# Kernel tuning notes

Measured on AMD Instinct MI355X. Metric: run time of the kernel, lower is better.

Reference implementation:

```python
"""Interleaved hybrid decoder trunk: forgetting attention (FoX) and stick-breaking attention.

Layer i uses token mixer (i mod 2): even layers = FoX forgetting attention, odd layers =
stick-breaking attention. Each layer is one Mamba-style widened mixer sub-layer:
  h = x @ W_in                      -> [q | k | v | z (| forget logits)]
  o = mixer(q, k, v (, log f))       (causal, swept in 128-query blocks)
  y = (o * silu(z)) @ W_out
  x = LayerNorm(alpha * x + y)       (DeepNorm post-norm)
No positional encoding anywhere; position information comes from the FoX decay and the
stick-breaking ordering.

Inputs:
  x          (BATCH, SEQ, D_MODEL)
  fox_w_in   (N_FOX, D_MODEL, 4*D_INNER + N_HEADS)
  fox_b_f    (N_FOX, N_HEADS)
  fox_w_out  (N_FOX, D_INNER, D_MODEL)
  sb_w_in    (N_SB, D_MODEL, 4*D_INNER)
  sb_w_out   (N_SB, D_INNER, D_MODEL)
  ln_g, ln_b (DEPTH, D_MODEL)
Output: (BATCH, SEQ, D_MODEL)
"""
import jax, jax.numpy as jnp
from jax import lax

D_MODEL = 1024
BATCH = 8
SEQ = 4096
DEPTH = 4

N_HEADS = 16
HEAD_DIM = 128
D_INNER = N_HEADS * HEAD_DIM
Q_BLOCK = 128
N_MIXERS = 2
LN_EPS = 1e-5
DEEPNORM_ALPHA = (2 * DEPTH) ** 0.25
DEEPNORM_BETA = (8 * DEPTH) ** -0.25
FOX_COLS = 4 * D_INNER + N_HEADS
SB_COLS = 4 * D_INNER
N_FOX = (DEPTH + 1) // 2
N_SB = DEPTH // 2


def _to_blocks(t):
    b, s = t.shape[:2]
    t = t.reshape((b, s // Q_BLOCK, Q_BLOCK) + t.shape[2:])
    return jnp.moveaxis(t, 1, 0)


def _from_blocks(t):
    nb, b, qb = t.shape[:3]
    return jnp.moveaxis(t, 0, 1).reshape(b, nb * qb, -1)


def forgetting_attention(q, k, v, log_f):
    """FoX: softmax(q.k/sqrt(d) + sum_{s<j<=t} log f_j), causal s<=t.
    q, k, v: (B, S, H, dh) f32; log_f: (B, S, H) f32."""
    s = q.shape[1]
    scale = HEAD_DIM ** -0.5
    cum = jnp.cumsum(log_f, axis=1)
    cum_k = jnp.transpose(cum, (0, 2, 1))
    k_pos = jnp.arange(s)

    def one_block(args):
        q_blk, c_blk, blk = args
        q_pos = blk * Q_BLOCK + jnp.arange(Q_BLOCK)
        logits = jnp.einsum('bqhd,bkhd->bhqk', q_blk, k) * scale
        logits = logits + jnp.transpose(c_blk, (0, 2, 1))[..., None] - cum_k[:, :, None, :]
        causal = k_pos[None, :] <= q_pos[:, None]
        logits = jnp.where(causal, logits, -jnp.inf)
        p = jax.nn.softmax(logits, axis=-1)
        return jnp.einsum('bhqk,bkhd->bqhd', p, v)

    nb = s // Q_BLOCK
    out = lax.map(one_block, (_to_blocks(q), _to_blocks(cum), jnp.arange(nb)))
    return _from_blocks(out)


def stick_breaking_attention(q, k, v):
    """Stick-breaking: beta = sigmoid(q.k/sqrt(d)); A[t,s] = beta[t,s] prod_{s<j<t}(1-beta[t,j]),
    strictly causal (s<t), no normalisation. q, k, v: (B, S, H, dh) f32."""
    s = q.shape[1]
    scale = HEAD_DIM ** -0.5
    k_pos = jnp.arange(s)

    def one_block(args):
        q_blk, blk = args
        q_pos = blk * Q_BLOCK + jnp.arange(Q_BLOCK)
        z = jnp.einsum('bqhd,bkhd->bhqk', q_blk, k) * scale
        strict = k_pos[None, :] < q_pos[:, None]
        log_one_minus = jnp.where(strict, jax.nn.log_sigmoid(-z), 0.0)
        remain = lax.cumsum(log_one_minus, axis=3, reverse=True) - log_one_minus
        weights = jnp.where(strict, jnp.exp(jax.nn.log_sigmoid(z) + remain), 0.0)
        return jnp.einsum('bhqk,bkhd->bqhd', weights, v)

    nb = s // Q_BLOCK
    out = lax.map(one_block, (_to_blocks(q), jnp.arange(nb)))
    return _from_blocks(out)


def _layer_norm(x, g, b):
    xf = x.astype(jnp.float32)
    mu = jnp.mean(xf, axis=-1, keepdims=True)
    var = jnp.mean(jnp.square(xf - mu), axis=-1, keepdims=True)
    y = (xf - mu) * lax.rsqrt(var + LN_EPS) * g.astype(jnp.float32) + b.astype(jnp.float32)
    return y.astype(x.dtype)


def setup_inputs(seed: int = 0) -> dict:
    key = jax.random.key(seed)
    ks = jax.random.split(key, 8)
    x = jax.random.normal(ks[0], (BATCH, SEQ, D_MODEL), jnp.float32)

    fox_scale = jnp.ones((FOX_COLS,), jnp.float32).at[2 * D_INNER:3 * D_INNER].set(DEEPNORM_BETA)
    sb_scale = jnp.ones((SB_COLS,), jnp.float32).at[2 * D_INNER:3 * D_INNER].set(DEEPNORM_BETA)
    fox_w_in = jax.random.normal(ks[1], (N_FOX, D_MODEL, FOX_COLS), jnp.float32) * (D_MODEL ** -0.5) * fox_scale
    sb_w_in = jax.random.normal(ks[2], (N_SB, D_MODEL, SB_COLS), jnp.float32) * (D_MODEL ** -0.5) * sb_scale
    fox_b_f = jax.random.uniform(ks[3], (N_FOX, N_HEADS), jnp.float32, minval=1.0, maxval=4.0)
    out_std = (D_INNER ** -0.5) * DEEPNORM_BETA
    fox_w_out = jax.random.normal(ks[4], (N_FOX, D_INNER, D_MODEL), jnp.float32) * out_std
    sb_w_out = jax.random.normal(ks[5], (N_SB, D_INNER, D_MODEL), jnp.float32) * out_std
    ln_g = 1.0 + 0.02 * jax.random.normal(ks[6], (DEPTH, D_MODEL), jnp.float32)
    ln_b = 0.02 * jax.random.normal(ks[7], (DEPTH, D_MODEL), jnp.float32)
    return {"x": x, "fox_w_in": fox_w_in, "fox_b_f": fox_b_f, "fox_w_out": fox_w_out,
            "sb_w_in": sb_w_in, "sb_w_out": sb_w_out, "ln_g": ln_g, "ln_b": ln_b}


def reference(x, fox_w_in, fox_b_f, fox_w_out, sb_w_in, sb_w_out, ln_g, ln_b):
    b, s, _ = x.shape
    for layer in range(DEPTH):
        slot = layer // N_MIXERS
        use_fox = (layer % N_MIXERS) == 0
        w_in = fox_w_in[slot] if use_fox else sb_w_in[slot]
        w_out = fox_w_out[slot] if use_fox else sb_w_out[slot]

        h = x @ w_in
        q = h[..., 0 * D_INNER:1 * D_INNER].reshape(b, s, N_HEADS, HEAD_DIM).astype(jnp.float32)
        k = h[..., 1 * D_INNER:2 * D_INNER].reshape(b, s, N_HEADS, HEAD_DIM).astype(jnp.float32)
        v = h[..., 2 * D_INNER:3 * D_INNER].reshape(b, s, N_HEADS, HEAD_DIM).astype(jnp.float32)
        z = h[..., 3 * D_INNER:4 * D_INNER]

        if use_fox:
            f_logit = h[..., 4 * D_INNER:].astype(jnp.float32)
            log_f = jax.nn.log_sigmoid(f_logit + fox_b_f[slot].astype(jnp.float32))
            o = forgetting_attention(q, k, v, log_f)
        else:
            o = stick_breaking_attention(q, k, v)

        y = (o.astype(x.dtype) * jax.nn.silu(z)) @ w_out
        x = _layer_norm(DEEPNORM_ALPHA * x + y, ln_g[layer], ln_b[layer])
    return x
```

## Files before the change

kernel.hip:

```cpp
#include <hip/hip_runtime.h>
#include <hip/hip_cooperative_groups.h>
#include <cstdio>
#include <cstdint>
namespace cg = cooperative_groups;
__device__ __forceinline__ int otid() { int t = threadIdx.x; asm volatile("" : "+v"(t)); return t; }
__device__ __forceinline__ int obid() { int t = blockIdx.x; asm volatile("" : "+s"(t)); return t; }
__device__ __forceinline__ int ogrid() { int t = gridDim.x; asm volatile("" : "+s"(t)); return t; }
namespace pg8 {
#define PG8_LAS __attribute__((address_space(3)))
typedef unsigned short bf16_t;
typedef short bf16x8 __attribute__((ext_vector_type(8)));
typedef float f32x4 __attribute__((ext_vector_type(4)));
typedef unsigned u32x4 __attribute__((ext_vector_type(4)));
constexpr int BM = 256, BK = 64, HALF = 128, HTB = HALF * BK * 2  , STAGE_BYTES = 8 * HTB, NXCD = 8, WGM = 8;

__host__ __device__ __forceinline__ int lds_byte(int r, int c) { const int st = (r >> 4) * 2 + (c >> 5), rr = r & 15, cc = c & 31, ob = rr * 64 + cc * 2; return st * 1024 + (ob ^ (((ob >> 9) & 1) << 5)); }
__host__ __device__ __forceinline__ void stage_rc(int b, int& R, int& C) { const int st = b / 1024, sb = b % 1024, swz = sb ^ (((sb >> 9) & 1) << 5); R = (st >> 1) * 16 + swz / 64; C = (st & 1) * 32 + (swz % 64) / 2; }
__host__ __device__ __forceinline__ int perm32(int rho) { const int n = rho >> 4, i = rho & 15; return 8 * (i >> 2) + 4 * n + (i & 3); }

struct Unit { int pm, pn; };
struct Gemm { const bf16_t* A; const bf16_t* Bt; int M, N, K; };

struct StaticOrder {
    int nM, nN, nwg, G, c;
    __host__ __device__ void init(int M, int N, int G_, int c_) { nM = M / BM; nN = N / BM; nwg = nM * nN; G = G_; c = c_; }
    __host__ __device__ bool next(int i, Unit& u) const {
        const long L = (long)i * G + c; if (L >= nwg) return false;
        int wgid = (int)L; { const int q = nwg / NXCD, r = nwg % NXCD, xcd = wgid % NXCD, off = wgid / NXCD; wgid = (xcd < r ? xcd * (q + 1) : r * (q + 1) + (xcd - r) * q) + off; }
        const int nig = WGM * nN, gid = wgid / nig, fm = gid * WGM, gsz = (nM - fm) < WGM ? (nM - fm) : WGM;
        u.pm = fm + ((wgid % nig) % gsz); u.pn = (wgid % nig) / gsz; return true;
    }
    __device__ __forceinline__ void a_ready(const Unit&) const {}
    __device__ __forceinline__ void done(const Unit&) const {}
};

__device__ __forceinline__ unsigned cvt_pk_bf16(float lo, float hi) { unsigned r; asm volatile("v_cvt_pk_bf16_f32 %0, %1, %2" : "=v"(r) : "v"(lo), "v"(hi)); return r; }
struct EpiQKVZ {
    static constexpr bool PERM = true, AFTER_DRAIN = false;
    bf16_t* O; size_t wstride; float qscale;
    __device__ __forceinline__ void operator()(const f32x4 (&acc)[2][2][4][2], const Unit& u, int wr, int wc, int fr, int fq) const {
        const int row0 = u.pm * BM + wr * 64 + fr; const int colt = u.pn * BM; const int which = colt >> 11; const int head0 = (colt & 2047) >> 7;
        const int d0 = wc * 32 + 8 * fq; bf16_t* base = O + (size_t)which * wstride;
#pragma unroll
        for (int ai = 0; ai < 2; ++ai)
#pragma unroll
            for (int m = 0; m < 4; ++m) { const int r = row0 + ai * HALF + m * 16; const int b = r >> 12, s = r & 4095;
#pragma unroll
                for (int bj = 0; bj < 2; ++bj) { bf16_t* ptr = base + ((size_t)((b * 16 + head0 + bj) * 4096 + s)) * 128 + d0;
                    f32x4 v0 = acc[ai][bj][m][0], v1 = acc[ai][bj][m][1];
                    if (which == 0) { v0 = v0 * qscale; v1 = v1 * qscale; }
                    if (which == 3) {
#pragma unroll
                        for (int j = 0; j < 4; ++j) { v0[j] = v0[j] * __builtin_amdgcn_rcpf(1.0f + __builtin_amdgcn_exp2f(-1.4426950408889634f * v0[j]));
                                                      v1[j] = v1[j] * __builtin_amdgcn_rcpf(1.0f + __builtin_amdgcn_exp2f(-1.4426950408889634f * v1[j])); } }
                    u32x4 w; w.x = cvt_pk_bf16(v0[0], v0[1]); w.y = cvt_pk_bf16(v0[2], v0[3]); w.z = cvt_pk_bf16(v1[0], v1[1]); w.w = cvt_pk_bf16(v1[2], v1[3]);
                    *(u32x4*)ptr = w; } }
    }
};
struct EpiRes {
    static constexpr bool PERM = false, AFTER_DRAIN = false;
    const float* xres; float* out; float alpha;
    __device__ __forceinline__ void operator()(const f32x4 (&acc)[2][2][4][2], const Unit& u, int wr, int wc, int fr, int fq) const {
        const int row0 = u.pm * BM + wr * 64 + fr; const int col0 = u.pn * BM + wc * 32 + 4 * fq;
#pragma unroll
        for (int ai = 0; ai < 2; ++ai)
#pragma unroll
            for (int m = 0; m < 4; ++m) { const size_t ro = (size_t)(row0 + ai * HALF + m * 16) * 1024;
#pragma unroll
                for (int bj = 0; bj < 2; ++bj)
#pragma unroll
                    for (int n = 0; n < 2; ++n) { const size_t o = ro + col0 + bj * HALF + 16 * n;
                        const f32x4 xr = *(const f32x4*)(xres + o); *(f32x4*)(out + o) = xr * alpha + acc[ai][bj][m][n]; } }
    }
};

template <class Epi, class Sched, bool ALIGN_EPI = false, bool SP2 = false>
__device__ __forceinline__ void gemm_phase(PG8_LAS unsigned char* lds, const Gemm g, const Sched& S, const Epi& E) {
    const int tid = otid(), wid = __builtin_amdgcn_readfirstlane(tid >> 6), lane = tid & 63, wr = wid >> 2, wc = wid & 3, fr = lane & 15, fq = lane >> 4;
    const int K = g.K, nt = K / BK;
    unsigned voffA[2], voffB[2];
#pragma unroll
    for (int i = 0; i < 2; ++i) { int R, C; stage_rc(tid * 16 + i * 8192, R, C); const int Rb = Epi::PERM ? ((R & ~31) + perm32(R & 31)) : R;
        voffA[i] = (unsigned)(R * K + C) * 2u; voffB[i] = (unsigned)(Rb * K + C) * 2u; }
    const size_t kstep = (size_t)(BK * 2);
    const size_t hstep = (size_t)HALF * K * 2;
    const size_t tstep = 2 * hstep;
    const unsigned ldsw = (unsigned)wid * 1024u;
    const int aoff = lds_byte(wr * 64 + fr, fq * 8), boff = lds_byte(wc * 32 + fr, fq * 8);
#define PG8_SA(b, h) (((b) * 2 + (h)) * HTB)
#define PG8_SB(b, h) ((4 + (b) * 2 + (h)) * HTB)
#define PG8_STAGE(bufoff, gbase, voff) do { _Pragma("unroll") for (int _i = 0; _i < 2; ++_i) \
        __builtin_amdgcn_global_load_lds((const unsigned*)((const char*)(gbase) + (voff)[_i]), (PG8_LAS unsigned*)(lds + (bufoff) + ldsw + _i * 8192), 16, 0, 0); } while (0)
#define PG8_LDA(dst, b, h) do { _Pragma("unroll") for (int m = 0; m < 4; ++m) _Pragma("unroll") for (int k = 0; k < 2; ++k) dst[m][k] = *(const PG8_LAS bf16x8*)(lds + PG8_SA(b, h) + aoff + m * 2048 + k * 1024); } while (0)
#define PG8_LDB(dst, b, h) do { _Pragma("unroll") for (int n = 0; n < 2; ++n) _Pragma("unroll") for (int k = 0; k < 2; ++k) dst[n][k] = *(const PG8_LAS bf16x8*)(lds + PG8_SB(b, h) + boff + n * 2048 + k * 1024); } while (0)
#define PG8_MMA(ai, bj, At, Bt) do { __builtin_amdgcn_s_setprio(1); _Pragma("unroll") for (int m = 0; m < 4; ++m) _Pragma("unroll") for (int n = 0; n < 2; ++n) _Pragma("unroll") for (int k = 0; k < 2; ++k) \
        acc[ai][bj][m][n] = __builtin_amdgcn_mfma_f32_16x16x32_bf16(Bt[n][k], At[m][k], acc[ai][bj][m][n], 0, 0, 0); __builtin_amdgcn_s_setprio(0); } while (0)
#define PG8_WAIT_V(n) asm volatile("s_waitcnt vmcnt(" #n ")" ::: "memory")
#define PG8_WAIT_L(n) asm volatile("s_waitcnt lgkmcnt(" #n ")" ::: "memory")
#define PG8_BAR __builtin_amdgcn_s_barrier()
#define PG8_SCHED __builtin_amdgcn_sched_barrier(0)
    Unit cur, nxt; int ui = 0;
    if (!S.next(0, cur)) return;
    f32x4 acc[2][2][4][2];
#pragma unroll
    for (int a = 0; a < 2; ++a)
#pragma unroll
        for (int b = 0; b < 2; ++b)
#pragma unroll
            for (int m = 0; m < 4; ++m)
#pragma unroll
                for (int n = 0; n < 2; ++n) acc[a][b][m][n] = (f32x4){0.f, 0.f, 0.f, 0.f};
    bf16x8 At[4][2], B0[2][2], B1[2][2];
    const char* cA = (const char*)g.A + (size_t)cur.pm * tstep; const char* cB = (const char*)g.Bt + (size_t)cur.pn * tstep;
    S.a_ready(cur);
    if constexpr (SP2) {
        PG8_STAGE(PG8_SB(0, 0), cB, voffB); PG8_STAGE(PG8_SB(0, 1), cB + hstep, voffB); PG8_STAGE(PG8_SA(0, 0), cA, voffA); PG8_STAGE(PG8_SA(0, 1), cA + hstep, voffA);
        if (wr == 1) PG8_BAR;
        PG8_WAIT_V(2); PG8_BAR;
        PG8_STAGE(PG8_SB(1, 0), cB + kstep, voffB); PG8_STAGE(PG8_SA(1, 0), cA + kstep, voffA); PG8_STAGE(PG8_SB(1, 1), cB + hstep + kstep, voffB);
        PG8_WAIT_V(6); PG8_BAR;
    } else {
        PG8_STAGE(PG8_SB(0, 0), cB, voffB); PG8_STAGE(PG8_SA(0, 0), cA, voffA); PG8_STAGE(PG8_SB(0, 1), cB + hstep, voffB); PG8_STAGE(PG8_SA(0, 1), cA + hstep, voffA);
        if (wr == 1) PG8_BAR;
        PG8_WAIT_V(4); PG8_BAR;
        PG8_STAGE(PG8_SB(1, 0), cB + kstep, voffB); PG8_STAGE(PG8_SA(1, 0), cA + kstep, voffA); PG8_STAGE(PG8_SB(1, 1), cB + hstep + kstep, voffB);
        PG8_WAIT_V(6); PG8_BAR;
    }
    for (;;) {
        const bool has_next = S.next(ui + 1, nxt);
        const char* nA = has_next ? (const char*)g.A + (size_t)nxt.pm * tstep : cA; const char* nB = has_next ? (const char*)g.Bt + (size_t)nxt.pn * tstep : cB;
        for (int t = 0; t < nt; t += 2) {
            const bool last = (t == nt - 2);
            const char* a1 = cA + (size_t)(t + 1) * kstep;
            const char* a2 = last ? nA : cA + (size_t)(t + 2) * kstep; const char* b2 = last ? nB : cB + (size_t)(t + 2) * kstep;
            const char* a3 = a2 + kstep; const char* b3 = b2 + kstep;
            if (last && has_next) S.a_ready(nxt);
            if constexpr (SP2) {
            PG8_LDB(B0, 0, 0); PG8_LDB(B1, 0, 1); PG8_SCHED; PG8_LDA(At, 0, 0); PG8_STAGE(PG8_SA(1, 1), a1 + hstep, voffA);
            PG8_WAIT_V(8); PG8_WAIT_L(0); PG8_BAR; PG8_MMA(0, 0, At, B0); PG8_MMA(0, 1, At, B1); PG8_BAR; PG8_SCHED;
            PG8_LDA(At, 0, 1); PG8_STAGE(PG8_SB(0, 0), b2, voffB); PG8_STAGE(PG8_SB(0, 1), b2 + hstep, voffB); PG8_STAGE(PG8_SA(0, 0), a2, voffA);
            PG8_WAIT_V(8); PG8_WAIT_L(0); PG8_BAR; PG8_MMA(1, 0, At, B0); PG8_MMA(1, 1, At, B1); PG8_BAR; PG8_SCHED;
            PG8_LDB(B0, 1, 0); PG8_LDB(B1, 1, 1); PG8_SCHED; PG8_LDA(At, 1, 0); PG8_STAGE(PG8_SA(0, 1), a2 + hstep, voffA);
            PG8_WAIT_V(8); PG8_WAIT_L(0); PG8_BAR; PG8_MMA(0, 0, At, B0); PG8_MMA(0, 1, At, B1); PG8_BAR; PG8_SCHED;
            PG8_LDA(At, 1, 1); PG8_STAGE(PG8_SB(1, 0), b3, voffB); PG8_STAGE(PG8_SB(1, 1), b3 + hstep, voffB); PG8_STAGE(PG8_SA(1, 0), a3, voffA);
            PG8_WAIT_V(8); PG8_WAIT_L(0); PG8_BAR; PG8_MMA(1, 0, At, B0); PG8_MMA(1, 1, At, B1); PG8_BAR; PG8_SCHED;
            } else {
            PG8_LDB(B0, 0, 0); PG8_SCHED; PG8_LDA(At, 0, 0); PG8_STAGE(PG8_SA(1, 1), a1 + hstep, voffA);
            PG8_WAIT_L(8); PG8_BAR; PG8_WAIT_L(0); PG8_MMA(0, 0, At, B0); PG8_BAR; PG8_SCHED;
            PG8_LDB(B1, 0, 1); PG8_STAGE(PG8_SB(0, 0), b2, voffB);
            PG8_BAR; PG8_WAIT_L(0); PG8_MMA(0, 1, At, B1); PG8_BAR;
            PG8_LDA(At, 0, 1); PG8_STAGE(PG8_SA(0, 0), a2, voffA);
            PG8_BAR; PG8_WAIT_L(0); PG8_MMA(1, 0, At, B0); PG8_BAR; PG8_SCHED;
            PG8_STAGE(PG8_SB(0, 1), b2 + hstep, voffB);
            PG8_WAIT_V(6); PG8_BAR; PG8_MMA(1, 1, At, B1); PG8_BAR;
            PG8_LDB(B0, 1, 0); PG8_SCHED; PG8_LDA(At, 1, 0); PG8_STAGE(PG8_SA(0, 1), a2 + hstep, voffA);
            PG8_WAIT_L(8); PG8_BAR; PG8_WAIT_L(0); PG8_MMA(0, 0, At, B0); PG8_BAR; PG8_SCHED;
            PG8_LDB(B1, 1, 1); PG8_STAGE(PG8_SB(1, 0), b3, voffB);
            PG8_BAR; PG8_WAIT_L(0); PG8_MMA(0, 1, At, B1); PG8_BAR;
            PG8_LDA(At, 1, 1); PG8_STAGE(PG8_SA(1, 0), a3, voffA);
            PG8_BAR; PG8_WAIT_L(0); PG8_MMA(1, 0, At, B0); PG8_BAR; PG8_SCHED;
            PG8_STAGE(PG8_SB(1, 1), b3 + hstep, voffB);
            PG8_WAIT_V(6); PG8_BAR; PG8_MMA(1, 1, At, B1); PG8_BAR;
            }
        }
        if constexpr (ALIGN_EPI) { if (wr == 0) PG8_BAR; }
        if constexpr (!Epi::AFTER_DRAIN) { E(acc, cur, wr, wc, fr, fq); S.done(cur); }
        if (!has_next) break;
#pragma unroll
        for (int a = 0; a < 2; ++a)
#pragma unroll
            for (int b = 0; b < 2; ++b)
#pragma unroll
                for (int m = 0; m < 4; ++m)
#pragma unroll
                    for (int n = 0; n < 2; ++n) acc[a][b][m][n] = (f32x4){0.f, 0.f, 0.f, 0.f};
        cur = nxt; cA = nA; cB = nB; ++ui;
        if constexpr (ALIGN_EPI) { if (wr == 1) PG8_BAR; }
    }
    PG8_WAIT_V(0);
    if constexpr (!ALIGN_EPI) { if (wr == 0) PG8_BAR; }
    PG8_BAR;
    if constexpr (Epi::AFTER_DRAIN) { E.fused(acc, cur, wr, wc, fr, fq, lds, wid, lane); S.done(cur); }
#undef PG8_SA
#undef PG8_SB
#undef PG8_STAGE
#undef PG8_LDA
#undef PG8_LDB
#undef PG8_MMA
#undef PG8_WAIT_V
#undef PG8_WAIT_L
#undef PG8_BAR
#undef PG8_SCHED
}
}
namespace att {
constexpr int D = 128, NW = 8, QBLK = 32, KVBLK = 64, QB = NW * QBLK, SEQ = 4096, GP = 2048  ;
constexpr int SHM_V = KVBLK * D * 2, SHM_K = KVBLK * D * 2;
constexpr int LDS_WS = 2 * SHM_V + 2 * SHM_K, LDS_BIAS = LDS_WS + NW * 64 * 4, LDS_FLAGS = LDS_BIAS + SEQ * 4, LDS_BYTES = LDS_FLAGS + 64;
typedef unsigned short bf16;
typedef short bf16x8 __attribute__((ext_vector_type(8)));
typedef short s16x4 __attribute__((ext_vector_type(4)));
typedef float f32x16 __attribute__((ext_vector_type(16)));
typedef float f32x4 __attribute__((ext_vector_type(4)));
typedef unsigned u32x4 __attribute__((ext_vector_type(4)));
typedef unsigned u32x2 __attribute__((ext_vector_type(2)));
#define KSWZ(row, colB) ((row) * 256 + ((colB) ^ (((row) & 7) << 4)))
#define SBAR() __builtin_amdgcn_sched_barrier(0)
__device__ __forceinline__ int v_st(int k, int c) { const int kk = (k & ~0xC) | ((k & 4) << 1) | ((k & 8) >> 1); return ((kk >> 3) * 4 + (c >> 5)) * 512 + ((kk & 7) * 32 + (c & 31)) * 2; }
__device__ __forceinline__ int v_rd_base(int lane) { return ((lane & 3) << 3) | (((lane >> 2) & 3) << 6) | (((lane >> 4) & 1) << 5) | (((lane >> 5) & 1) << 8); }
constexpr int v_rd_off(int d0, int ks, int half) { return d0 * 512 + ks * 4096 + half * 2048; }
__device__ __forceinline__ int crow(int r, int hi) { return (r & 3) + 8 * (r >> 2) + 4 * hi; }
__device__ __forceinline__ unsigned cvtpk(float lo, float hi) { unsigned r; asm volatile("v_cvt_pk_bf16_f32 %0, %1, %2" : "=v"(r) : "v"(lo), "v"(hi)); return r; }
__device__ __forceinline__ bf16x8 ld8(const bf16* p) { return *reinterpret_cast<const bf16x8*>(p); }
__device__ __forceinline__ float bf2f(bf16 v) { return __uint_as_float((unsigned)v << 16); }
__device__ __forceinline__ int key_of_slot(int sr) { return ((sr >> 2) & 1) * 32 + (sr & 3) + ((sr >> 3) << 2); }
__device__ __forceinline__ void mask_tile(f32x16& p0, f32x16& p1, int dq) {
    const float NEG = -__builtin_inff();
#pragma unroll
    for (int r = 0; r < 16; ++r) { if (r > dq) p0[r] = NEG; if (r + 16 > dq) p1[r] = NEG; }
}
constexpr float THR2 = 11.5f;
__device__ __forceinline__ void partialSM(f32x16& p0, f32x16& p1, float& m_reg, float& mn, float& alpha) {
    float pmax = p0[0];
#pragma unroll
    for (int r = 1; r < 16; ++r) pmax = fmaxf(pmax, p0[r]);
#pragma unroll
    for (int r = 0; r < 16; ++r) pmax = fmaxf(pmax, p1[r]);
    { auto rr = __builtin_amdgcn_permlane32_swap(__float_as_uint(pmax), __float_as_uint(pmax), false, false);
      pmax = fmaxf(__uint_as_float(rr[0]), __uint_as_float(rr[1])); }
    if (__builtin_expect(__all((pmax - m_reg) <= THR2), 1)) { mn = m_reg; alpha = 1.f; }
    else { mn = fmaxf(m_reg, pmax); alpha = __builtin_amdgcn_exp2f(m_reg - mn); m_reg = mn; }
#pragma unroll
    for (int r = 0; r < 16; ++r) p0[r] = p0[r] - mn;
#pragma unroll
    for (int r = 0; r < 16; ++r) p1[r] = p1[r] - mn;
#pragma unroll
    for (int r = 0; r < 16; ++r) p0[r] = __builtin_amdgcn_exp2f(p0[r]);
}
#define PK4(P, B_, OUT) do { unsigned a0 = cvtpk(P[B_+0], P[B_+1]), a1 = cvtpk(P[B_+2], P[B_+3]);                          \
        unsigned b0 = cvtpk(P[B_+4], P[B_+5]), b1 = cvtpk(P[B_+6], P[B_+7]);                                             \
        auto r0 = __builtin_amdgcn_permlane32_swap(a0, b0, false, false); auto r1 = __builtin_amdgcn_permlane32_swap(a1, b1, false, false); \
        u32x4 w = {r0[0], r1[0], r0[1], r1[1]}; OUT = *reinterpret_cast<bf16x8*>(&w); } while (0)
__device__ __forceinline__ void finishSM(f32x16& p0, f32x16& p1, float alpha, float& l_reg, bf16x8& pa0, bf16x8& pa1, bf16x8& pa2, bf16x8& pa3) {
#pragma unroll
    for (int r = 0; r < 16; ++r) p1[r] = __builtin_amdgcn_exp2f(p1[r]);
    float ps = 0;
#pragma unroll
    for (int r = 0; r < 16; ++r) ps += p0[r];
#pragma unroll
    for (int r = 0; r < 16; ++r) ps += p1[r];
    { auto rr = __builtin_amdgcn_permlane32_swap(__float_as_uint(ps), __float_as_uint(ps), false, false);
      ps = __uint_as_float(rr[0]) + __uint_as_float(rr[1]); }
    l_reg = l_reg * alpha + ps;
    PK4(p0, 0, pa0); PK4(p0, 8, pa1); PK4(p1, 0, pa2); PK4(p1, 8, pa3);
}
__device__ __forceinline__ void sb_math(f32x16& p0, f32x16& p1, float& R, int hi, bf16x8& pa0, bf16x8& pa1, bf16x8& pa2, bf16x8& pa3) {
    float run = 0.f;
#pragma unroll
    for (int r = 15; r >= 0; --r) { const float z = fminf(p1[r], 64.f); run -= __builtin_amdgcn_logf(1.0f + __builtin_amdgcn_exp2f(z)); p1[r] = z + run; }
#pragma unroll
    for (int r = 15; r >= 0; --r) { const float z = fminf(p0[r], 64.f); run -= __builtin_amdgcn_logf(1.0f + __builtin_amdgcn_exp2f(z)); p0[r] = z + run; }
    const auto rr = __builtin_amdgcn_permlane32_swap(__float_as_uint(run), __float_as_uint(run), false, false);
    const float partner = hi ? __uint_as_float(rr[0]) : __uint_as_float(rr[1]);
    const float base = hi ? R : R + partner;
    R = R + (run + partner);
#pragma unroll
    for (int r = 0; r < 16; ++r) p0[r] = __builtin_amdgcn_exp2f(p0[r] + base);
#pragma unroll
    for (int r = 0; r < 16; ++r) p1[r] = __builtin_amdgcn_exp2f(p1[r] + base);
    PK4(p0, 0, pa0); PK4(p0, 8, pa1); PK4(p1, 0, pa2); PK4(p1, 8, pa3);
}
template <int KB, bool BIAS>
__device__ __forceinline__ void qkt(f32x16& p0, f32x16& p1, const char* K_lds, int r32, int hi, const bf16x8* qr, const float* bias_t) {
    if constexpr (BIAS) {
#pragma unroll
        for (int i = 0; i < 4; ++i) { const f32x4 a = *(const f32x4*)(bias_t + 4 * i), b = *(const f32x4*)(bias_t + 16 + 4 * i);
            p0[4 * i] = a[0]; p0[4 * i + 1] = a[1]; p0[4 * i + 2] = a[2]; p0[4 * i + 3] = a[3]; p1[4 * i] = b[0]; p1[4 * i + 1] = b[1]; p1[4 * i + 2] = b[2]; p1[4 * i + 3] = b[3]; }
    } else { p0 = f32x16{}; p1 = f32x16{}; }
    const char* kb[4];
#pragma unroll
    for (int dd = 0; dd < 4; ++dd) kb[dd] = K_lds + KB * SHM_K + KSWZ(r32, (dd * 16 + hi * 8) * 2);
#pragma unroll
    for (int d0 = 0; d0 < 8; ++d0) { const char* a = kb[d0 & 3] + (d0 >> 2) * 128;
        bf16x8 b0 = *reinterpret_cast<const bf16x8*>(a);
        bf16x8 b1 = *reinterpret_cast<const bf16x8*>(a + 32 * 256);
        p0 = __builtin_amdgcn_mfma_f32_32x32x16_bf16(b0, qr[d0], p0, 0, 0, 0);
        p1 = __builtin_amdgcn_mfma_f32_32x32x16_bf16(b1, qr[d0], p1, 0, 0, 0); }
}
template <int VB>
__device__ __forceinline__ void pv_tile(f32x16* o, int vb0, bf16x8 pa0, bf16x8 pa1, bf16x8 pa2, bf16x8 pa3) {
#define TRRD(dst, off) asm volatile("ds_read_b64_tr_b16 %0, %1 offset:%2" : "=&v"(dst) : "v"(vb0), "i"(off) : "memory")
#define PV_D0(d0) do { s16x4 l0, l1, l2, l3, h0, h1, h2, h3; constexpr int b_ = VB * SHM_V + v_rd_off(d0, 0, 0);   \
        TRRD(l0, b_); TRRD(h0, b_ + 2048); TRRD(l1, b_ + 4096); TRRD(h1, b_ + 6144); TRRD(l2, b_ + 8192); TRRD(h2, b_ + 10240); TRRD(l3, b_ + 12288); TRRD(h3, b_ + 14336); \
        asm volatile("s_waitcnt lgkmcnt(0)" ::: "memory"); SBAR();   \
        o[d0] = __builtin_amdgcn_mfma_f32_32x32x16_bf16((bf16x8){l0[0], l0[1], l0[2], l0[3], h0[0], h0[1], h0[2], h0[3]}, pa0, o[d0], 0, 0, 0);   \
        o[d0] = __builtin_amdgcn_mfma_f32_32x32x16_bf16((bf16x8){l1[0], l1[1], l1[2], l1[3], h1[0], h1[1], h1[2], h1[3]}, pa1, o[d0], 0, 0, 0);   \
        o[d0] = __builtin_amdgcn_mfma_f32_32x32x16_bf16((bf16x8){l2[0], l2[1], l2[2], l2[3], h2[0], h2[1], h2[2], h2[3]}, pa2, o[d0], 0, 0, 0);   \
        o[d0] = __builtin_amdgcn_mfma_f32_32x32x16_bf16((bf16x8){l3[0], l3[1], l3[2], l3[3], h3[0], h3[1], h3[2], h3[3]}, pa3, o[d0], 0, 0, 0); } while (0)
    PV_D0(0); PV_D0(1); PV_D0(2); PV_D0(3);
#undef PV_D0
#undef TRRD
}
struct BlockRef { const bf16* Q; const bf16* K; const bf16* V; const bf16* Z; bf16* G; const float* cum; int P0; };
struct Seam { bf16x8 qr[8]; bf16x8 st_v0, st_v1, st_k0, st_k1; };
#define ROW(p, k0, rr) ((p) + (size_t)((k0) + (rr)) * D + sc)
#define VMW() asm volatile("s_waitcnt vmcnt(0)" ::: "memory")
#define VMWN(n) asm volatile("s_waitcnt vmcnt(%0)" :: "i"(n) : "memory")
#define SLOAD_H(Kp, Vp, k0) do { S.st_v0 = ld8(ROW(Vp, k0, asr)); S.st_v1 = ld8(ROW(Vp, k0, asr + 16));              \
                                 S.st_k0 = ld8(ROW(Kp, k0, asr)); S.st_k1 = ld8(ROW(Kp, k0, asr + 16)); } while (0)
#define SWRITE_HK(bf) do { *(bf16x8*)(K_lds + (bf) * SHM_K + kws) = S.st_k0; *(bf16x8*)(K_lds + (bf) * SHM_K + kws + 32 * 256) = S.st_k1; } while (0)
#define SWRITE_HV(bf) do { *(bf16x8*)(V_lds + (bf) * SHM_V + vst0) = S.st_v0; *(bf16x8*)(V_lds + (bf) * SHM_V + vst1) = S.st_v1; } while (0)
#define SWRITE_H(bf) do { SWRITE_HV(bf); SWRITE_HK(bf); } while (0)
#define GATED_STORE(RL) do { const float rl_ = (RL); const bf16* Zw = cur.Z + (size_t)(wid * QBLK + r32) * D + 4 * hi; bf16* Gw = cur.G + (size_t)(wid * QBLK + r32) * GP + 4 * hi;   \
    _Pragma("unroll") for (int d0 = 0; d0 < 4; ++d0) { _Pragma("unroll") for (int g_ = 0; g_ < 4; ++g_) { const u32x2 zz = *(const u32x2*)(Zw + d0 * 32 + 8 * g_);                            \
        const float v0 = o[d0][4 * g_ + 0] * rl_ * __uint_as_float(zz.x << 16), v1 = o[d0][4 * g_ + 1] * rl_ * __uint_as_float(zz.x & 0xffff0000u);                                       \
        const float v2 = o[d0][4 * g_ + 2] * rl_ * __uint_as_float(zz.y << 16), v3 = o[d0][4 * g_ + 3] * rl_ * __uint_as_float(zz.y & 0xffff0000u);                                       \
        u32x2 w_; w_.x = cvtpk(v0, v1); w_.y = cvtpk(v2, v3); *(u32x2*)(Gw + d0 * 32 + 8 * g_) = w_; } } } while (0)

__device__ __forceinline__ void fox_prime(const BlockRef& cur, char* lds, Seam& S) {
    const int tid = otid(), wid = __builtin_amdgcn_readfirstlane(tid >> 6), lane = tid & 63, r32 = lane & 31, hi = lane >> 5;
    const int sr = tid >> 4, sc = (tid & 15) * 8, asr = key_of_slot(sr), kws = KSWZ(sr, sc * 2); char* K_lds = lds + 2 * SHM_V;
#pragma unroll
    for (int d0 = 0; d0 < 8; ++d0) S.qr[d0] = ld8(cur.Q + (size_t)(wid * QBLK + r32) * D + d0 * 16 + hi * 8);
    SLOAD_H(cur.K, cur.V, 0); VMW(); SWRITE_HK(0);
    __syncthreads();
}
__device__ __forceinline__ void fox_block(const BlockRef& cur, const BlockRef& nxt, char* lds, Seam& S) {
    const int tid = otid(), wid = __builtin_amdgcn_readfirstlane(tid >> 6), lane = tid & 63, r32 = lane & 31, hi = lane >> 5;
    const int NT = (cur.P0 + QB) / KVBLK;
    const int qlo = cur.P0 + wid * QBLK, qm = qlo + r32 - 32 * hi;
    char* V_lds = lds; char* K_lds = lds + 2 * SHM_V;
    float* bias = (float*)(lds + LDS_BIAS);
    { const float cref = cur.cum[cur.P0]; SBAR();
_Pragma("unroll 1")
      for (int s = tid; s < cur.P0 + QB; s += NW * 64) bias[s] = cref - cur.cum[s];
      SBAR(); }
    __syncthreads();
    const float* bias_l = bias + hi * 32;
    float m_reg = -1e30f, l_reg = 0; f32x16 o[4] = {};
    const int sr = tid >> 4, sc = (tid & 15) * 8, asr = key_of_slot(sr), vst0 = v_st(sr, sc), vst1 = v_st(32 + sr, sc), kws = KSWZ(sr, sc * 2);
    const int vb0 = (int)(uintptr_t)V_lds + v_rd_base(lane);
    const bf16* Kh = cur.K; const bf16* Vh = cur.V;
#define RESC(a) do { if (__any((a) < 1.f)) { _Pragma("unroll") for (int d_ = 0; d_ < 4; ++d_) _Pragma("unroll") for (int r = 0; r < 16; ++r) o[d_][r] *= (a); } } while (0)
#define KBASE(t) ((t) * KVBLK)
#define MASKT(P0_, P1_, t) do { const int kb_ = KBASE(t); if (kb_ + KVBLK - 1 > qlo) mask_tile(P0_, P1_, qm - kb_); } while (0)
    constexpr int NQL = 8;
#define SEAM_K0() do { VMWN(NQL); SWRITE_HK(0); SBAR(); } while (0)
    f32x16 pA0, pA1, pB0, pB1; float mnA, mnB, alA, alB; bf16x8 pa0, pa1, pa2, pa3;
    SWRITE_HV(0); SBAR();
    if (NT > 1) SLOAD_H(Kh, Vh, KBASE(1));
    SBAR(); qkt<0, true>(pA0, pA1, K_lds, r32, hi, S.qr, bias_l + KBASE(0));
    MASKT(pA0, pA1, 0); partialSM(pA0, pA1, m_reg, mnA, alA);
    if (NT > 1) { VMW(); SWRITE_H(1); }
    __syncthreads();
#define HALF_STEP(PX0, PX1, mnX, alX, PY0, PY1, alY, t, KB, VB, SB) do {                                                      \
        SBAR(); qkt<KB, true>(PX0, PX1, K_lds, r32, hi, S.qr, bias_l + KBASE(t));                                             \
        finishSM(PY0, PY1, alY, l_reg, pa0, pa1, pa2, pa3); SBAR();                                                           \
        if ((t) + 1 < NT) { SLOAD_H(Kh, Vh, KBASE((t) + 1)); SBAR(); }                                                        \
        pv_tile<VB>(o, vb0, pa0, pa1, pa2, pa3); MASKT(PX0, PX1, (t)); partialSM(PX0, PX1, m_reg, mnX, alX);                  \
        __syncthreads();                                                                                                      \
        if ((t) + 1 < NT) { VMW(); SWRITE_H(SB); }                                                                            \
        RESC(alX); __syncthreads(); } while (0)
    for (int t = 1; t + 1 < NT; t += 2) {
        HALF_STEP(pB0, pB1, mnB, alB, pA0, pA1, alA, t, 1, 0, 0);
        HALF_STEP(pA0, pA1, mnA, alA, pB0, pB1, alB, t + 1, 0, 1, 1);
    }
    const bool even = (NT & 1) == 0;
    if (even) { SBAR(); qkt<1, true>(pB0, pB1, K_lds, r32, hi, S.qr, bias_l + KBASE(NT - 1)); SBAR(); }
    SLOAD_H(nxt.K, nxt.V, 0); SBAR();
#pragma unroll
    for (int d0 = 0; d0 < 8; ++d0) S.qr[d0] = ld8(nxt.Q + (size_t)(wid * QBLK + r32) * D + d0 * 16 + hi * 8);
    SBAR();
    finishSM(pA0, pA1, alA, l_reg, pa0, pa1, pa2, pa3); SBAR();
    pv_tile<0>(o, vb0, pa0, pa1, pa2, pa3);
    if (even) { MASKT(pB0, pB1, NT - 1); partialSM(pB0, pB1, m_reg, mnB, alB); __syncthreads(); RESC(alB);
        finishSM(pB0, pB1, alB, l_reg, pa0, pa1, pa2, pa3); SBAR(); pv_tile<1>(o, vb0, pa0, pa1, pa2, pa3); }
    SBAR(); SEAM_K0();
    GATED_STORE(__builtin_amdgcn_rcpf(l_reg));
    __syncthreads();
#undef RESC
#undef MASKT
#undef SEAM_K0
#undef HALF_STEP
}
constexpr float SB_EXIT = 128.f;
__device__ __forceinline__ void sb_block(const BlockRef& cur, char* lds) {
    const int tid = otid(), wid = __builtin_amdgcn_readfirstlane(tid >> 6), lane = tid & 63, r32 = lane & 31, hi = lane >> 5;
    const int NT = (cur.P0 + QB) / KVBLK;
    const int qlo = cur.P0 + wid * QBLK, qm = qlo + r32 - 32 * hi - 1;
    char* V_lds = lds; char* K_lds = lds + 2 * SHM_V;
    volatile unsigned* flags = (volatile unsigned*)(lds + LDS_FLAGS);
    const int sr = tid >> 4, sc = (tid & 15) * 8, asr = key_of_slot(sr), vst0 = v_st(sr, sc), vst1 = v_st(32 + sr, sc), kws = KSWZ(sr, sc * 2);
    const int vb0 = (int)(uintptr_t)V_lds + v_rd_base(lane);
    const bf16* Kh = cur.K; const bf16* Vh = cur.V;
    Seam S;
#pragma unroll
    for (int d0 = 0; d0 < 8; ++d0) S.qr[d0] = ld8(cur.Q + (size_t)(wid * QBLK + r32) * D + d0 * 16 + hi * 8);
    float R = 0.f; f32x16 o[4] = {};
    int j = NT - 1;
    SLOAD_H(Kh, Vh, j * KVBLK); VMW(); SWRITE_H(0);
    __syncthreads();
    f32x16 p0, p1; bf16x8 pa0, pa1, pa2, pa3;
#define SB_STEP(KB, NB, PAR) {                                                                                                 \
        const bool more = j > 0; const int kb_ = j * KVBLK;                                                                   \
        if (more) { SLOAD_H(Kh, Vh, kb_ - KVBLK); SBAR(); }                                                                   \
        if (kb_ <= qlo + QBLK - 2) {                                       \
            qkt<KB, false>(p0, p1, K_lds, r32, hi, S.qr, nullptr);                                                            \
            if (kb_ + KVBLK - 1 > qlo - 1) mask_tile(p0, p1, qm - kb_);                                                       \
            sb_math(p0, p1, R, hi, pa0, pa1, pa2, pa3); SBAR();                                                               \
            pv_tile<KB>(o, vb0, pa0, pa1, pa2, pa3); }                                                                        \
        const unsigned dn = __all(R < -SB_EXIT) ? 1u : 0u;                                                                    \
        if (lane == 0) flags[(PAR) * 8 + wid] = dn;                                                                           \
        if (more) { VMW(); SWRITE_H(NB); }                                                                                    \
        __syncthreads();                                                                                                      \
        unsigned alld = flags[(PAR) * 8 + (lane & 7)]; alld = __all(alld != 0u) ? 1u : 0u;                                     \
        --j; if (!more || alld) break; }
    for (;;) { SB_STEP(0, 1, 0) SB_STEP(1, 0, 1) }
#undef SB_STEP
    GATED_STORE(1.0f);
    __syncthreads();
}
#undef ROW
#undef VMW
#undef VMWN
#undef SLOAD_H
#undef SWRITE_HK
#undef SWRITE_HV
#undef SWRITE_H
#undef GATED_STORE
#undef PK4
}
constexpr int NB = 8, SEQ = 4096, DM = 1024, DI = 2048, NH = 16, DEPTH = 4, FOXC = 4 * DI + NH, SBC = 4 * DI;
constexpr int MTOT = NB * SEQ, NHALF = 2, BH = NB / NHALF, MH = BH * SEQ;
constexpr float LN_EPS = 1e-5f, ALPHA = 1.681792830507429f  , LOG2E = 1.4426950408889634f, QSCALE = 0.08838834764831845f * LOG2E;
constexpr size_t MiB = 1u << 20;
constexpr size_t WS_LOGF = 1 * MiB;
constexpr size_t WS_CUM = 3 * MiB;
constexpr size_t WS_WIN = 8 * MiB;
constexpr size_t WS_WOUT = 72 * MiB;
constexpr size_t WS_XB = 88 * MiB;
constexpr size_t WS_QKVZ = 152 * MiB;
constexpr size_t WS_G = 408 * MiB;
constexpr size_t WS_END = 472 * MiB;
constexpr int LDS_MISC = 131072, LDS_TOTAL = LDS_MISC + 1024;
static_assert(att::LDS_BYTES <= LDS_MISC && pg8::STAGE_BYTES <= LDS_MISC, "LDS map");

struct Params { const float* x; const float* fox_w_in; const float* fox_b_f; const float* fox_w_out; const float* sb_w_in; const float* sb_w_out; const float* ln_g; const float* ln_b; float* out; unsigned char* ws; };

typedef float f32x4 __attribute__((ext_vector_type(4)));
typedef unsigned u32x4 __attribute__((ext_vector_type(4)));
typedef unsigned u32x2 __attribute__((ext_vector_type(2)));
__device__ __forceinline__ float wave_sum(float v) {
#pragma unroll
    for (int o = 32; o >= 1; o >>= 1) v += __shfl_xor(v, o);
    return v;
}
__device__ __forceinline__ void transpose_tile(const float* W, int ld, int K, unsigned short* Wt, int k0, int n0, float* scr  ) {
    const int t = otid();
    { const int kk = t >> 3, nn = (t & 7) * 8; const float* src = W + (size_t)(k0 + kk) * ld + n0 + nn;
      const f32x4 a = *(const f32x4*)src, b = *(const f32x4*)(src + 4); float* d = scr + kk * 65 + nn;
      d[0] = a[0]; d[1] = a[1]; d[2] = a[2]; d[3] = a[3]; d[4] = b[0]; d[5] = b[1]; d[6] = b[2]; d[7] = b[3]; }
    __syncthreads();
    { const int nn = t >> 3, kk = (t & 7) * 8; float v[8];
#pragma unroll
      for (int j = 0; j < 8; ++j) v[j] = scr[(kk + j) * 65 + nn];
      u32x4 w; w.x = pg8::cvt_pk_bf16(v[0], v[1]); w.y = pg8::cvt_pk_bf16(v[2], v[3]); w.z = pg8::cvt_pk_bf16(v[4], v[5]); w.w = pg8::cvt_pk_bf16(v[6], v[7]);
      *(u32x4*)(Wt + (size_t)(n0 + nn) * K + k0 + kk) = w; }
    __syncthreads();
}
__device__ __forceinline__ void row_phase(const float* src, float* dstf, unsigned short* xb, float* logf2, const float* g, const float* bta, const float* wf  , const float* bf,
                                          int row_lo, int row_hi, unsigned char* lds) {
    const int tid = otid(), wid = tid >> 6, lane = tid & 63;
    float* wl = (float*)lds;
    if (wf) { for (int i = tid; i < 1024 * 4; i += 512) { const int c = i >> 2, j = i & 3; const f32x4 w = *(const f32x4*)(wf + (size_t)c * FOXC + 8192 + 4 * j);
                  wl[(4 * j + 0) * 1024 + c] = w[0]; wl[(4 * j + 1) * 1024 + c] = w[1]; wl[(4 * j + 2) * 1024 + c] = w[2]; wl[(4 * j + 3) * 1024 + c] = w[3]; }
              __syncthreads(); }
    for (int r = row_lo + obid() * 8 + wid; r < row_hi; r += ogrid() * 8) {
        f32x4 v[4];
#pragma unroll
        for (int i = 0; i < 4; ++i) v[i] = *(const f32x4*)(src + (size_t)r * DM + i * 256 + lane * 4);
        if (g) {
            float s = 0.f;
#pragma unroll
            for (int i = 0; i < 4; ++i) s += (v[i][0] + v[i][1]) + (v[i][2] + v[i][3]);
            const float mu = wave_sum(s) * (1.0f / DM); float q = 0.f;
#pragma unroll
            for (int i = 0; i < 4; ++i) { v[i] = v[i] - mu; q += (v[i][0] * v[i][0] + v[i][1] * v[i][1]) + (v[i][2] * v[i][2] + v[i][3] * v[i][3]); }
            const float rstd = 1.0f / sqrtf(wave_sum(q) * (1.0f / DM) + LN_EPS);
#pragma unroll
            for (int i = 0; i < 4; ++i) { const f32x4 gg = *(const f32x4*)(g + i * 256 + lane * 4), bb = *(const f32x4*)(bta + i * 256 + lane * 4);
                v[i] = v[i] * rstd * gg + bb; *(f32x4*)(dstf + (size_t)r * DM + i * 256 + lane * 4) = v[i]; }
        }
        if (xb) {
#pragma unroll
            for (int i = 0; i < 4; ++i) { u32x2 w; w.x = pg8::cvt_pk_bf16(v[i][0], v[i][1]); w.y = pg8::cvt_pk_bf16(v[i][2], v[i][3]); *(u32x2*)(xb + (size_t)r * DM + i * 256 + lane * 4) = w; }
        }
        if (wf) {
            float mine = 0.f;
#pragma unroll
            for (int h = 0; h < 16; ++h) { float a = 0.f;
#pragma unroll
                for (int i = 0; i < 4; ++i) { const f32x4 w = *(const f32x4*)(wl + h * 1024 + i * 256 + lane * 4); a += (v[i][0] * w[0] + v[i][1] * w[1]) + (v[i][2] * w[2] + v[i][3] * w[3]); }
                a = wave_sum(a); if (lane == h) mine = a; }
            if (lane < 16) { const float xx = mine + bf[lane]; const float ls = fminf(xx, 0.f) - log1pf(expf(-fabsf(xx))); logf2[(size_t)r * 16 + lane] = ls * LOG2E; }
        }
    }
}
__device__ __forceinline__ void cumsum_seq(const float* lf  , float* cum, float* scr  ) {
    const int tid = otid(), wid = tid >> 6, lane = tid & 63;
    float v[8]; float run = 0.f;
#pragma unroll
    for (int i = 0; i < 8; ++i) { run += lf[(size_t)(tid * 8 + i) * 16]; v[i] = run; }
    float inc = run;
#pragma unroll
    for (int o = 1; o < 64; o <<= 1) { const float t = __shfl_up(inc, o); if (lane >= o) inc += t; }
    if (lane == 63) scr[wid] = inc;
    __syncthreads();
    float off = inc - run;
    for (int w = 0; w < wid; ++w) off += scr[w];
#pragma unroll
    for (int i = 0; i < 8; ++i) cum[tid * 8 + i] = v[i] + off;
    __syncthreads();
}


#define WS_PTRS(p) unsigned char* ws = (p).ws; float* logf2 = (float*)(ws + WS_LOGF); float* cum = (float*)(ws + WS_CUM); unsigned short* win = (unsigned short*)(ws + WS_WIN); unsigned short* wout = (unsigned short*)(ws + WS_WOUT); \
    unsigned short* xb = (unsigned short*)(ws + WS_XB); unsigned short* qkvz = (unsigned short*)(ws + WS_QKVZ); unsigned short* gbuf = (unsigned short*)(ws + WS_G);       \
    (void)logf2; (void)cum; (void)win; (void)wout; (void)xb; (void)qkvz; (void)gbuf
constexpr size_t PLANE = (size_t)MH * DI;
__device__ __forceinline__ int vcu_of(int G, int bx) { return (G % 8 == 0) ? (bx % 8) * (G / 8) + bx / 8 : bx; }

__device__ __forceinline__ void ph_prologue(const Params& p, unsigned char* lds) {
    WS_PTRS(p); const int G = ogrid(), bx = obid();
    constexpr int T_IN = (DM / 64) * (8192 / 64), T_OUT = (DI / 64) * (DM / 64), T_L = T_IN + T_OUT;
    for (int t = bx; t < DEPTH * T_L; t += G) {
        const int l = t / T_L, u = t % T_L, slot = l >> 1; const bool fox = (l & 1) == 0;
        if (u < T_IN) { const float* W = fox ? p.fox_w_in + (size_t)slot * DM * FOXC : p.sb_w_in + (size_t)slot * DM * SBC;
            transpose_tile(W, fox ? FOXC : SBC, DM, win + (size_t)l * 8192 * DM, (u % (DM / 64)) * 64, (u / (DM / 64)) * 64, (float*)lds); }
        else { const int uu = u - T_IN; const float* W = (fox ? p.fox_w_out : p.sb_w_out) + (size_t)slot * DI * DM;
            transpose_tile(W, DM, DI, wout + (size_t)l * DM * DI, (uu % (DI / 64)) * 64, (uu / (DI / 64)) * 64, (float*)lds); }
    }
    row_phase(p.x, nullptr, xb, logf2, nullptr, nullptr, p.fox_w_in, p.fox_b_f, 0, MTOT, lds);
}
__device__ __forceinline__ void ph_inproj(const Params& p, int hf, int l, unsigned char* lds) {
    WS_PTRS(p); const int G = ogrid(), bx = obid(); const bool fox = (l & 1) == 0;
    if (fox && bx < BH * NH) { const int b = bx / NH, h = bx % NH;
        cumsum_seq(logf2 + ((size_t)(hf * BH + b) * SEQ) * 16 + h, cum + (size_t)bx * SEQ, (float*)(lds + LDS_MISC)); }
    pg8::Gemm g{xb + (size_t)hf * MH * DM, win + (size_t)l * 8192 * DM, MH, 8192, DM}; pg8::StaticOrder S; S.init(MH, 8192, G, bx);
    pg8::EpiQKVZ E{qkvz, PLANE, QSCALE};
    pg8::gemm_phase<pg8::EpiQKVZ, pg8::StaticOrder, true, true>((PG8_LAS unsigned char*)lds, g, S, E);
}
__device__ __forceinline__ att::BlockRef blk_ref(unsigned short* qkvz, unsigned short* gbuf, const float* cum, int bh, int qb) {
    const size_t ho = (size_t)bh * SEQ * 128, qo = ho + (size_t)qb * att::QB * 128;
    att::BlockRef r; r.Q = qkvz + qo; r.K = qkvz + PLANE + ho; r.V = qkvz + 2 * PLANE + ho; r.Z = qkvz + 3 * PLANE + qo;
    r.G = gbuf + ((size_t)(bh / NH) * SEQ + (size_t)qb * att::QB) * DI + (bh % NH) * 128; r.cum = cum + (size_t)bh * SEQ; r.P0 = qb * att::QB; return r;
}
__device__ __forceinline__ void ph_fox(const Params& p, unsigned char* lds) {
    WS_PTRS(p); const int G = ogrid(), vcu = vcu_of(G, obid());
    constexpr int NQB = SEQ / att::QB, NX = NQB / 2, TOTAL = BH * NH * NX;
    int L = vcu; if (L >= TOTAL) return;
    int pass = 0;
    att::BlockRef cur = blk_ref(qkvz, gbuf, cum, L / NX, L % NX); att::Seam S;
    att::fox_prime(cur, (char*)lds, S);
    for (;;) {
        const bool more_pass = pass == 0, more_item = L + G < TOTAL, last = !more_pass && !more_item;
        int passn = pass + 1, Ln = L; if (!more_pass) { passn = 0; Ln = more_item ? L + G : L; }
        const int xn = Ln % NX; const att::BlockRef nxt = last ? cur : blk_ref(qkvz, gbuf, cum, Ln / NX, passn ? NQB - 1 - xn : xn);
        att::fox_block(cur, nxt, (char*)lds, S);
        if (last) break;
        cur = nxt; pass = passn; L = Ln;
    }
}
__device__ __forceinline__ void ph_sb(const Params& p, unsigned char* lds) {
    WS_PTRS(p); const int G = ogrid(), vcu = vcu_of(G, obid());
    constexpr int NQB = SEQ / att::QB, TOTAL = BH * NH * NQB;
    for (int L = vcu; L < TOTAL; L += G) { const att::BlockRef r = blk_ref(qkvz, gbuf, cum, L / NQB, L % NQB); att::sb_block(r, (char*)lds); }
}
__device__ __forceinline__ void ph_outproj(const Params& p, int hf, int l, unsigned char* lds) {
    WS_PTRS(p); const int G = ogrid(), bx = obid(); const size_t ro = (size_t)hf * MH * DM;
    pg8::Gemm g{gbuf, wout + (size_t)l * DM * DI, MH, DM, DI}; pg8::StaticOrder S; S.init(MH, DM, G, bx);
    pg8::EpiRes E{(l == 0 ? p.x : p.out) + ro, p.out + ro, ALPHA};
    pg8::gemm_phase<pg8::EpiRes, pg8::StaticOrder, true, true>((PG8_LAS unsigned char*)lds, g, S, E);
}
__device__ __forceinline__ void ph_rows(const Params& p, int hf, int l, unsigned char* lds) {
    WS_PTRS(p); const bool nfox = (l + 1 < DEPTH) && (((l + 1) & 1) == 0); const int ns = (l + 1) >> 1;
    row_phase(p.out, p.out, (l + 1 < DEPTH) ? xb : nullptr, logf2, p.ln_g + l * DM, p.ln_b + l * DM,
              nfox ? p.fox_w_in + (size_t)ns * DM * FOXC : nullptr, nfox ? p.fox_b_f + ns * NH : nullptr, hf * MH, hf * MH + MH, lds);
}


#define LAS __attribute__((address_space(3)))
#define XB_TMO      128
#define XB_XCNT(j)  (256  + 64 * (j))
#define XB_XSUB(j)  (1280 + 64 * (j))
#define XB_XGEN(j)  (2304 + 64 * (j))
#define XB_TOP      3328
#define XB_TOPGEN   3392
#define XCD_BAR_WORDS 3456
#define XB_SPIN_CAP (1u << 20)
__device__ __forceinline__ unsigned xb_ld(unsigned* p)              { return __hip_atomic_load(p, __ATOMIC_RELAXED, __HIP_MEMORY_SCOPE_AGENT); }
__device__ __forceinline__ unsigned xb_add(unsigned* p, unsigned v) { return __hip_atomic_fetch_add(p, v, __ATOMIC_RELAXED, __HIP_MEMORY_SCOPE_AGENT); }
__device__ __forceinline__ unsigned xb_xcc_id() { return (unsigned)__builtin_amdgcn_s_getreg((3 << 11) | 20) & 0xFu; }
#define XB_SPIN(cond, bar) do { unsigned _sp = 0; while (cond) { __builtin_amdgcn_s_sleep(1); \
    if ((++_sp & 255u) == 0u) { if (xb_ld(&(bar)[XB_TMO])) break; if (_sp > XB_SPIN_CAP) { atomicAdd(&(bar)[XB_TMO], 1u); break; } } } } while (0)
__device__ __forceinline__ void xcd_barrier_complete(unsigned* bar, unsigned x, unsigned& nloc, unsigned& nx) {
    const unsigned G = gridDim.x * gridDim.y * gridDim.z;
    unsigned sum, cnt, mine, sp = 0u;
    for (;;) {
        sum = 0u; cnt = 0u; mine = 0u;
#pragma unroll
        for (unsigned j = 0; j < 16; ++j) { const unsigned c = xb_ld(&bar[XB_XCNT(j)]); sum += c; cnt += (c > 0u) ? 1u : 0u; mine = (j == x) ? c : mine; }
        if (sum == G) break;
        __builtin_amdgcn_s_sleep(1);
        if ((++sp & 255u) == 0u) { if (xb_ld(&bar[XB_TMO])) break; if (sp > XB_SPIN_CAP) { atomicAdd(&bar[XB_TMO], 1u); break; } }
    }
    nloc = mine > 0u ? mine : 1u; nx = cnt > 0u ? cnt : 1u;
}
__device__ __forceinline__ void xcd_barrier(unsigned* bar, volatile LAS unsigned* st) {
    asm volatile("s_waitcnt vmcnt(0)" ::: "memory");
    __syncthreads();
    if (threadIdx.x == 0) {
        const unsigned x = xb_xcc_id();
        __builtin_amdgcn_s_waitcnt(0);
        unsigned nloc = st[0], nx = st[1];
        if (nloc == 0u) { xcd_barrier_complete(bar, x, nloc, nx); st[0] = nloc; st[1] = nx; }
        const unsigned old = xb_add(&bar[XB_XSUB(x)], 1u);
        const unsigned gen = old / nloc;
        if (old + 1u == (gen + 1u) * nloc) {
            __builtin_amdgcn_fence(__ATOMIC_RELEASE, "agent");
            asm volatile("s_waitcnt vmcnt(0)" ::: "memory");
            const unsigned og = xb_add(&bar[XB_TOP], 1u);
            const unsigned tg = og / nx;
            if (og + 1u == (tg + 1u) * nx) xb_add(&bar[XB_TOPGEN], 1u);
            else XB_SPIN(xb_ld(&bar[XB_TOPGEN]) == tg, bar);
            __builtin_amdgcn_fence(__ATOMIC_ACQUIRE, "agent");
            xb_add(&bar[XB_XGEN(x)], 1u);
            asm volatile("s_waitcnt vmcnt(0)" ::: "memory");
        } else {
            XB_SPIN(xb_ld(&bar[XB_XGEN(x)]) == gen, bar);
            __builtin_amdgcn_fence(__ATOMIC_ACQUIRE, "agent");
            asm volatile("s_waitcnt vmcnt(0)" ::: "memory");
        }
    }
    __syncthreads();
}

#ifndef N_LAUNCH_MODE
#define N_LAUNCH_MODE 1
#endif
#if N_LAUNCH_MODE == 0
__global__ void __launch_bounds__(512, 2) k_prologue(Params p) { extern __shared__ __attribute__((aligned(16))) unsigned char lds[]; ph_prologue(p, lds); }
__global__ void __launch_bounds__(512, 2) k_inproj(Params p, int hf, int l) { extern __shared__ __attribute__((aligned(16))) unsigned char lds[]; ph_inproj(p, hf, l, lds); }
__global__ void __launch_bounds__(512, 2) k_fox(Params p) { extern __shared__ __attribute__((aligned(16))) unsigned char lds[]; ph_fox(p, lds); }
__global__ void __launch_bounds__(512, 2) k_sb(Params p) { extern __shared__ __attribute__((aligned(16))) unsigned char lds[]; ph_sb(p, lds); }
__global__ void __launch_bounds__(512, 2) k_outproj(Params p, int hf, int l) { extern __shared__ __attribute__((aligned(16))) unsigned char lds[]; ph_outproj(p, hf, l, lds); }
__global__ void __launch_bounds__(512, 2) k_rows(Params p, int hf, int l) { extern __shared__ __attribute__((aligned(16))) unsigned char lds[]; ph_rows(p, hf, l, lds); }
#else
#ifndef REP_SYNC
#define REP_SYNC 1
#endif
#ifndef REP_INPROJ
#define REP_INPROJ 1
#endif
#ifndef REP_FOX
#define REP_FOX 1
#endif
#ifndef REP_SB
#define REP_SB 1
#endif
#define GSYNC() do { for (int rs_ = 0; rs_ < REP_SYNC; ++rs_) { PENV(); xcd_barrier((unsigned*)p.ws, (volatile LAS unsigned*)(lds + LDS_MISC + 512)); } } while (0)
#define PENV() const Params* pp_ = (const Params*)__builtin_amdgcn_kernarg_segment_ptr(); asm volatile("" : "+s"(pp_)); const Params& p = *pp_
__global__ void __launch_bounds__(512, 2) fox_sb_mega(Params p_unused) {
    extern __shared__ __attribute__((aligned(16))) unsigned char lds[];
    cg::grid_group grid = cg::this_grid();
    if (threadIdx.x < 2) ((volatile LAS unsigned*)(lds + LDS_MISC + 512))[threadIdx.x] = 0u;
    __syncthreads();
    { PENV(); if (threadIdx.x == 0) (void)xb_add((unsigned*)p.ws + XB_XCNT(xb_xcc_id()), 1u); }
    { PENV(); ph_prologue(p, lds); }
    grid.sync();
    GSYNC();
    for (int hf = 0; hf < NHALF; ++hf)
        for (int l = 0; l < DEPTH; ++l) {
            for (int rep = 0; rep < REP_INPROJ; ++rep) { PENV(); ph_inproj(p, hf, l, lds); }
            GSYNC();
            if ((l & 1) == 0) { for (int rep = 0; rep < REP_FOX; ++rep) { PENV(); ph_fox(p, lds); } } else { for (int rep = 0; rep < REP_SB; ++rep) { PENV(); ph_sb(p, lds); } }
            GSYNC();
            { PENV(); ph_outproj(p, hf, l, lds); }
            GSYNC();
            { PENV(); ph_rows(p, hf, l, lds); }
            GSYNC();
        }
}
#endif

extern "C" void kernel_launch(void* const* d_in, const int* in_sizes, int n_in, void* d_out, int out_size, void* d_ws, size_t ws_size, hipStream_t stream) {
    static int grid = 0;
    if (grid == 0) {
        if (n_in != 8 || in_sizes[0] != MTOT * DM || out_size != MTOT * DM || ws_size < WS_END) { fprintf(stderr, "kernel_launch: unexpected shapes (n_in %d, in0 %d, out %d, ws %zu)\n", n_in, n_in > 0 ? in_sizes[0] : -1, out_size, ws_size); grid = -1; return; }
        int dev = 0, cus = 0;
        (void)hipGetDevice(&dev); (void)hipDeviceGetAttribute(&cus, hipDeviceAttributeMultiprocessorCount, dev);
#if N_LAUNCH_MODE == 0
        bool ok = hipFuncSetAttribute((const void*)k_prologue, hipFuncAttributeMaxDynamicSharedMemorySize, LDS_TOTAL) == hipSuccess;
        ok = ok && hipFuncSetAttribute((const void*)k_inproj, hipFuncAttributeMaxDynamicSharedMemorySize, LDS_TOTAL) == hipSuccess;
        ok = ok && hipFuncSetAttribute((const void*)k_fox, hipFuncAttributeMaxDynamicSharedMemorySize, LDS_TOTAL) == hipSuccess;
        ok = ok && hipFuncSetAttribute((const void*)k_sb, hipFuncAttributeMaxDynamicSharedMemorySize, LDS_TOTAL) == hipSuccess;
        ok = ok && hipFuncSetAttribute((const void*)k_outproj, hipFuncAttributeMaxDynamicSharedMemorySize, LDS_TOTAL) == hipSuccess;
        ok = ok && hipFuncSetAttribute((const void*)k_rows, hipFuncAttributeMaxDynamicSharedMemorySize, LDS_TOTAL) == hipSuccess;
        if (!ok) { fprintf(stderr, "kernel_launch: hipFuncSetAttribute failed\n"); grid = -1; return; }
#else
        int per_cu = 0;
        if (hipFuncSetAttribute((const void*)fox_sb_mega, hipFuncAttributeMaxDynamicSharedMemorySize, LDS_TOTAL) != hipSuccess) { fprintf(stderr, "kernel_launch: hipFuncSetAttribute failed\n"); grid = -1; return; }
        if (hipOccupancyMaxActiveBlocksPerMultiprocessor(&per_cu, (const void*)fox_sb_mega, 512, LDS_TOTAL) != hipSuccess || per_cu < 1) { fprintf(stderr, "kernel_launch: occupancy query says %d\n", per_cu); }
        (void)hipGetLastError();
#endif
        grid = cus > 0 ? cus : 256;
    }
    if (grid < 0) return;
    Params p{};
    p.x = (const float*)d_in[0]; p.fox_w_in = (const float*)d_in[1]; p.fox_b_f = (const float*)d_in[2]; p.fox_w_out = (const float*)d_in[3];
    p.sb_w_in = (const float*)d_in[4]; p.sb_w_out = (const float*)d_in[5]; p.ln_g = (const float*)d_in[6]; p.ln_b = (const float*)d_in[7];
    p.out = (float*)d_out; p.ws = (unsigned char*)d_ws;
#if N_LAUNCH_MODE != 0
    if (hipMemsetAsync(d_ws, 0, 16384, stream) != hipSuccess) { fprintf(stderr, "kernel_launch: memset failed\n"); return; }
#endif
#if N_LAUNCH_MODE == 0
    k_prologue<<<grid, 512, LDS_TOTAL, stream>>>(p);
    for (int hf = 0; hf < NHALF; ++hf)
        for (int l = 0; l < DEPTH; ++l) {
            k_inproj<<<grid, 512, LDS_TOTAL, stream>>>(p, hf, l);
            if ((l & 1) == 0) k_fox<<<grid, 512, LDS_TOTAL, stream>>>(p); else k_sb<<<grid, 512, LDS_TOTAL, stream>>>(p);
            k_outproj<<<grid, 512, LDS_TOTAL, stream>>>(p, hf, l);
            k_rows<<<grid, 512, LDS_TOTAL, stream>>>(p, hf, l);
        }
#else
    void* args[] = {&p};
    hipError_t e = hipLaunchCooperativeKernel((const void*)fox_sb_mega, dim3(grid), dim3(512), args, LDS_TOTAL, stream);
    if (e != hipSuccess) fprintf(stderr, "cooperative launch failed: %s (grid %d)\n", hipGetErrorString(e), grid);
#endif
}
```

Baseline: 5.646 ms.

## Skip decayed FoX key blocks via norm bounds and use an atomic work queue

Adds two new phases before each FoX attention pass. The first computes per-row q/k norms and a diagonal logit bound. The second uses a Cauchy-Schwarz bound plus the cumulative forget-gate decay to find, for each query block, the first key block that can still matter. FoX attention then starts its key loop at that block, skipping key tiles whose contribution falls below a threshold. Work is now handed out through per-XCD atomic counters instead of a static order, and half of the Q fragments move from registers into LDS to relieve register pressure. This trades two extra grid syncs and an approximate (tolerance-bounded) pruning of attention work for much less QK/PV compute on long sequences with strong decay.

```diff
diff --git a/kernel.hip b/kernel.hip
--- a/kernel.hip
+++ b/kernel.hip
@@ -196,7 +196,7 @@
 namespace att {
 constexpr int D = 128, NW = 8, QBLK = 32, KVBLK = 64, QB = NW * QBLK, SEQ = 4096, GP = 2048  ;
 constexpr int SHM_V = KVBLK * D * 2, SHM_K = KVBLK * D * 2;
-constexpr int LDS_WS = 2 * SHM_V + 2 * SHM_K, LDS_BIAS = LDS_WS + NW * 64 * 4, LDS_FLAGS = LDS_BIAS + SEQ * 4, LDS_BYTES = LDS_FLAGS + 64;
+constexpr int LDS_WS = 2 * SHM_V + 2 * SHM_K, LDS_BIAS = LDS_WS + NW * 64 * 4, LDS_FLAGS = LDS_BIAS + SEQ * 4, LDS_QHI = LDS_FLAGS + 64, LDS_BYTES = LDS_QHI + NW * 4096;
 typedef unsigned short bf16;
 typedef short bf16x8 __attribute__((ext_vector_type(8)));
 typedef short s16x4 __attribute__((ext_vector_type(4)));
@@ -270,8 +270,8 @@
     for (int r = 0; r < 16; ++r) p1[r] = __builtin_amdgcn_exp2f(p1[r] + base);
     PK4(p0, 0, pa0); PK4(p0, 8, pa1); PK4(p1, 0, pa2); PK4(p1, 8, pa3);
 }
-template <int KB, bool BIAS>
-__device__ __forceinline__ void qkt(f32x16& p0, f32x16& p1, const char* K_lds, int r32, int hi, const bf16x8* qr, const float* bias_t) {
+template <int KB, bool BIAS, bool QHI = false>
+__device__ __forceinline__ void qkt(f32x16& p0, f32x16& p1, const char* K_lds, int r32, int hi, const bf16x8* qr, const float* bias_t, const char* qhi = nullptr) {
     if constexpr (BIAS) {
 #pragma unroll
         for (int i = 0; i < 4; ++i) { const f32x4 a = *(const f32x4*)(bias_t + 4 * i), b = *(const f32x4*)(bias_t + 16 + 4 * i);
@@ -284,8 +284,9 @@
     for (int d0 = 0; d0 < 8; ++d0) { const char* a = kb[d0 & 3] + (d0 >> 2) * 128;
         bf16x8 b0 = *reinterpret_cast<const bf16x8*>(a);
         bf16x8 b1 = *reinterpret_cast<const bf16x8*>(a + 32 * 256);
-        p0 = __builtin_amdgcn_mfma_f32_32x32x16_bf16(b0, qr[d0], p0, 0, 0, 0);
-        p1 = __builtin_amdgcn_mfma_f32_32x32x16_bf16(b1, qr[d0], p1, 0, 0, 0); }
+        bf16x8 qv; if (QHI && d0 >= 4) qv = *reinterpret_cast<const bf16x8*>(qhi + (d0 - 4) * 1024); else qv = qr[d0];
+        p0 = __builtin_amdgcn_mfma_f32_32x32x16_bf16(b0, qv, p0, 0, 0, 0);
+        p1 = __builtin_amdgcn_mfma_f32_32x32x16_bf16(b1, qv, p1, 0, 0, 0); }
 }
 template <int VB>
 __device__ __forceinline__ void pv_tile(f32x16* o, int vb0, bf16x8 pa0, bf16x8 pa1, bf16x8 pa2, bf16x8 pa3) {
@@ -301,8 +302,15 @@
 #undef PV_D0
 #undef TRRD
 }
-struct BlockRef { const bf16* Q; const bf16* K; const bf16* V; const bf16* Z; bf16* G; const float* cum; int P0; };
-struct Seam { bf16x8 qr[8]; bf16x8 st_v0, st_v1, st_k0, st_k1; };
+constexpr size_t VOFF = (size_t)4 * 16 * 4096 * 128, ZOFF = 3 * VOFF;
+struct BlockRef { const bf16* Q; const bf16* K; bf16* G; const float* cum; int P0; int j0; };
+struct Queue { unsigned* ctr; int x; int nperq;
+    __device__ __forceinline__ int fetch() const {
+_Pragma("unroll 1")
+        for (int k = 0; k < 8; ++k) { const int xq = (x + k) & 7; const unsigned old = __hip_atomic_fetch_add(ctr + xq * 16, 1u, __ATOMIC_RELAXED, __HIP_MEMORY_SCOPE_AGENT);
+            if (old < (unsigned)nperq) return xq * nperq + (int)old; } return -1; } };
+struct Seam { bf16x8 qr[4]; bf16x8 st_v0, st_v1, st_k0, st_k1; };
+struct SeamSB { bf16x8 qr[8]; bf16x8 st_v0, st_v1, st_k0, st_k1; };
 #define ROW(p, k0, rr) ((p) + (size_t)((k0) + (rr)) * D + sc)
 #define VMW() asm volatile("s_waitcnt vmcnt(0)" ::: "memory")
 #define VMWN(n) asm volatile("s_waitcnt vmcnt(%0)" :: "i"(n) : "memory")
@@ -311,7 +319,7 @@
 #define SWRITE_HK(bf) do { *(bf16x8*)(K_lds + (bf) * SHM_K + kws) = S.st_k0; *(bf16x8*)(K_lds + (bf) * SHM_K + kws + 32 * 256) = S.st_k1; } while (0)
 #define SWRITE_HV(bf) do { *(bf16x8*)(V_lds + (bf) * SHM_V + vst0) = S.st_v0; *(bf16x8*)(V_lds + (bf) * SHM_V + vst1) = S.st_v1; } while (0)
 #define SWRITE_H(bf) do { SWRITE_HV(bf); SWRITE_HK(bf); } while (0)
-#define GATED_STORE(RL) do { const float rl_ = (RL); const bf16* Zw = cur.Z + (size_t)(wid * QBLK + r32) * D + 4 * hi; bf16* Gw = cur.G + (size_t)(wid * QBLK + r32) * GP + 4 * hi;   \
+#define GATED_STORE(RL) do { const float rl_ = (RL); const bf16* Zw = cur.Q + ZOFF + (size_t)(wid * QBLK + r32) * D + 4 * hi; bf16* Gw = cur.G + (size_t)(wid * QBLK + r32) * GP + 4 * hi;   \
     _Pragma("unroll") for (int d0 = 0; d0 < 4; ++d0) { _Pragma("unroll") for (int g_ = 0; g_ < 4; ++g_) { const u32x2 zz = *(const u32x2*)(Zw + d0 * 32 + 8 * g_);                            \
         const float v0 = o[d0][4 * g_ + 0] * rl_ * __uint_as_float(zz.x << 16), v1 = o[d0][4 * g_ + 1] * rl_ * __uint_as_float(zz.x & 0xffff0000u);                                       \
         const float v2 = o[d0][4 * g_ + 2] * rl_ * __uint_as_float(zz.y << 16), v3 = o[d0][4 * g_ + 3] * rl_ * __uint_as_float(zz.y & 0xffff0000u);                                       \
@@ -320,41 +328,47 @@
 __device__ __forceinline__ void fox_prime(const BlockRef& cur, char* lds, Seam& S) {
     const int tid = otid(), wid = __builtin_amdgcn_readfirstlane(tid >> 6), lane = tid & 63, r32 = lane & 31, hi = lane >> 5;
     const int sr = tid >> 4, sc = (tid & 15) * 8, asr = key_of_slot(sr), kws = KSWZ(sr, sc * 2); char* K_lds = lds + 2 * SHM_V;
-#pragma unroll
-    for (int d0 = 0; d0 < 8; ++d0) S.qr[d0] = ld8(cur.Q + (size_t)(wid * QBLK + r32) * D + d0 * 16 + hi * 8);
-    SLOAD_H(cur.K, cur.V, 0); VMW(); SWRITE_HK(0);
-    __syncthreads();
-}
-__device__ __forceinline__ void fox_block(const BlockRef& cur, const BlockRef& nxt, char* lds, Seam& S) {
+    char* qhi = lds + LDS_QHI + wid * 4096 + lane * 16;
+#pragma unroll
+    for (int d0 = 0; d0 < 4; ++d0) S.qr[d0] = ld8(cur.Q + (size_t)(wid * QBLK + r32) * D + d0 * 16 + hi * 8);
+#pragma unroll
+    for (int d0 = 4; d0 < 8; ++d0) *(bf16x8*)(qhi + (d0 - 4) * 1024) = ld8(cur.Q + (size_t)(wid * QBLK + r32) * D + d0 * 16 + hi * 8);
+    SLOAD_H(cur.K, cur.K + VOFF, cur.j0 * KVBLK); VMW(); SWRITE_HK(0);
+    __syncthreads();
+}
+__device__ __forceinline__ int fox_block(const BlockRef& cur, const BlockRef& nxt, char* lds, Seam& S, const Queue& q) {
     const int tid = otid(), wid = __builtin_amdgcn_readfirstlane(tid >> 6), lane = tid & 63, r32 = lane & 31, hi = lane >> 5;
-    const int NT = (cur.P0 + QB) / KVBLK;
+    const int j_lo = cur.j0, NT = (cur.P0 + QB) / KVBLK - j_lo;
     const int qlo = cur.P0 + wid * QBLK, qm = qlo + r32 - 32 * hi;
     char* V_lds = lds; char* K_lds = lds + 2 * SHM_V;
     float* bias = (float*)(lds + LDS_BIAS);
+    volatile int* qw = (volatile int*)(lds + LDS_FLAGS + 32);
+    if (tid == 0) qw[0] = q.fetch();
     { const float cref = cur.cum[cur.P0]; SBAR();
 _Pragma("unroll 1")
-      for (int s = tid; s < cur.P0 + QB; s += NW * 64) bias[s] = cref - cur.cum[s];
+      for (int s = j_lo * KVBLK + tid; s < cur.P0 + QB; s += NW * 64) bias[s] = cref - cur.cum[s];
       SBAR(); }
     __syncthreads();
-    const float* bias_l = bias + hi * 32;
+    const int fetched = __builtin_amdgcn_readfirstlane(qw[0]);
+    const float* bias_l = bias + hi * 32; char* qhi = lds + LDS_QHI + wid * 4096 + lane * 16;
     float m_reg = -1e30f, l_reg = 0; f32x16 o[4] = {};
     const int sr = tid >> 4, sc = (tid & 15) * 8, asr = key_of_slot(sr), vst0 = v_st(sr, sc), vst1 = v_st(32 + sr, sc), kws = KSWZ(sr, sc * 2);
     const int vb0 = (int)(uintptr_t)V_lds + v_rd_base(lane);
-    const bf16* Kh = cur.K; const bf16* Vh = cur.V;
+    const bf16* Kh = cur.K; const bf16* Vh = cur.K + VOFF;
 #define RESC(a) do { if (__any((a) < 1.f)) { _Pragma("unroll") for (int d_ = 0; d_ < 4; ++d_) _Pragma("unroll") for (int r = 0; r < 16; ++r) o[d_][r] *= (a); } } while (0)
-#define KBASE(t) ((t) * KVBLK)
+#define KBASE(t) ((j_lo + (t)) * KVBLK)
 #define MASKT(P0_, P1_, t) do { const int kb_ = KBASE(t); if (kb_ + KVBLK - 1 > qlo) mask_tile(P0_, P1_, qm - kb_); } while (0)
-    constexpr int NQL = 8;
+    constexpr int NQL = 4;
 #define SEAM_K0() do { VMWN(NQL); SWRITE_HK(0); SBAR(); } while (0)
     f32x16 pA0, pA1, pB0, pB1; float mnA, mnB, alA, alB; bf16x8 pa0, pa1, pa2, pa3;
     SWRITE_HV(0); SBAR();
     if (NT > 1) SLOAD_H(Kh, Vh, KBASE(1));
-    SBAR(); qkt<0, true>(pA0, pA1, K_lds, r32, hi, S.qr, bias_l + KBASE(0));
+    SBAR(); qkt<0, true, true>(pA0, pA1, K_lds, r32, hi, S.qr, bias_l + KBASE(0), qhi);
     MASKT(pA0, pA1, 0); partialSM(pA0, pA1, m_reg, mnA, alA);
     if (NT > 1) { VMW(); SWRITE_H(1); }
     __syncthreads();
 #define HALF_STEP(PX0, PX1, mnX, alX, PY0, PY1, alY, t, KB, VB, SB) do {                                                      \
-        SBAR(); qkt<KB, true>(PX0, PX1, K_lds, r32, hi, S.qr, bias_l + KBASE(t));                                             \
+        SBAR(); qkt<KB, true, true>(PX0, PX1, K_lds, r32, hi, S.qr, bias_l + KBASE(t), qhi);                                             \
         finishSM(PY0, PY1, alY, l_reg, pa0, pa1, pa2, pa3); SBAR();                                                           \
         if ((t) + 1 < NT) { SLOAD_H(Kh, Vh, KBASE((t) + 1)); SBAR(); }                                                        \
         pv_tile<VB>(o, vb0, pa0, pa1, pa2, pa3); MASKT(PX0, PX1, (t)); partialSM(PX0, PX1, m_reg, mnX, alX);                  \
@@ -366,18 +380,24 @@
         HALF_STEP(pA0, pA1, mnA, alA, pB0, pB1, alB, t + 1, 0, 1, 1);
     }
     const bool even = (NT & 1) == 0;
-    if (even) { SBAR(); qkt<1, true>(pB0, pB1, K_lds, r32, hi, S.qr, bias_l + KBASE(NT - 1)); SBAR(); }
-    SLOAD_H(nxt.K, nxt.V, 0); SBAR();
-#pragma unroll
-    for (int d0 = 0; d0 < 8; ++d0) S.qr[d0] = ld8(nxt.Q + (size_t)(wid * QBLK + r32) * D + d0 * 16 + hi * 8);
+    if (even) { SBAR(); qkt<1, true, true>(pB0, pB1, K_lds, r32, hi, S.qr, bias_l + KBASE(NT - 1), qhi); SBAR(); }
+    SLOAD_H(nxt.K, nxt.K + VOFF, nxt.j0 * KVBLK); SBAR();
+#pragma unroll
+    for (int d0 = 0; d0 < 4; ++d0) S.qr[d0] = ld8(nxt.Q + (size_t)(wid * QBLK + r32) * D + d0 * 16 + hi * 8);
     SBAR();
     finishSM(pA0, pA1, alA, l_reg, pa0, pa1, pa2, pa3); SBAR();
     pv_tile<0>(o, vb0, pa0, pa1, pa2, pa3);
     if (even) { MASKT(pB0, pB1, NT - 1); partialSM(pB0, pB1, m_reg, mnB, alB); __syncthreads(); RESC(alB);
         finishSM(pB0, pB1, alB, l_reg, pa0, pa1, pa2, pa3); SBAR(); pv_tile<1>(o, vb0, pa0, pa1, pa2, pa3); }
     SBAR(); SEAM_K0();
+    bf16x8 qt[4];
+#pragma unroll
+    for (int d0 = 4; d0 < 8; ++d0) qt[d0 - 4] = ld8(nxt.Q + (size_t)(wid * QBLK + r32) * D + d0 * 16 + hi * 8);
     GATED_STORE(__builtin_amdgcn_rcpf(l_reg));
-    __syncthreads();
+#pragma unroll
+    for (int d0 = 0; d0 < 4; ++d0) *(bf16x8*)(qhi + d0 * 1024) = qt[d0];
+    __syncthreads();
+    return fetched;
 #undef RESC
 #undef MASKT
 #undef SEAM_K0
@@ -392,8 +412,8 @@
     volatile unsigned* flags = (volatile unsigned*)(lds + LDS_FLAGS);
     const int sr = tid >> 4, sc = (tid & 15) * 8, asr = key_of_slot(sr), vst0 = v_st(sr, sc), vst1 = v_st(32 + sr, sc), kws = KSWZ(sr, sc * 2);
     const int vb0 = (int)(uintptr_t)V_lds + v_rd_base(lane);
-    const bf16* Kh = cur.K; const bf16* Vh = cur.V;
-    Seam S;
+    const bf16* Kh = cur.K; const bf16* Vh = cur.K + VOFF;
+    SeamSB S;
 #pragma unroll
     for (int d0 = 0; d0 < 8; ++d0) S.qr[d0] = ld8(cur.Q + (size_t)(wid * QBLK + r32) * D + d0 * 16 + hi * 8);
     float R = 0.f; f32x16 o[4] = {};
@@ -436,6 +456,9 @@
 constexpr size_t MiB = 1u << 20;
 constexpr size_t WS_LOGF = 1 * MiB;
 constexpr size_t WS_CUM = 3 * MiB;
+constexpr size_t WS_QN = 4 * MiB;
+constexpr size_t WS_JLO = 7 * MiB;
+constexpr int CW_QUEUE = 4096;
 constexpr size_t WS_WIN = 8 * MiB;
 constexpr size_t WS_WOUT = 72 * MiB;
 constexpr size_t WS_XB = 88 * MiB;
@@ -521,71 +544,6 @@
 #pragma unroll
     for (int i = 0; i < 8; ++i) cum[tid * 8 + i] = v[i] + off;
     __syncthreads();
-}
-
-
-#define WS_PTRS(p) unsigned char* ws = (p).ws; float* logf2 = (float*)(ws + WS_LOGF); float* cum = (float*)(ws + WS_CUM); unsigned short* win = (unsigned short*)(ws + WS_WIN); unsigned short* wout = (unsigned short*)(ws + WS_WOUT); \
-    unsigned short* xb = (unsigned short*)(ws + WS_XB); unsigned short* qkvz = (unsigned short*)(ws + WS_QKVZ); unsigned short* gbuf = (unsigned short*)(ws + WS_G);       \
-    (void)logf2; (void)cum; (void)win; (void)wout; (void)xb; (void)qkvz; (void)gbuf
-constexpr size_t PLANE = (size_t)MH * DI;
-__device__ __forceinline__ int vcu_of(int G, int bx) { return (G % 8 == 0) ? (bx % 8) * (G / 8) + bx / 8 : bx; }
-
-__device__ __forceinline__ void ph_prologue(const Params& p, unsigned char* lds) {
-    WS_PTRS(p); const int G = ogrid(), bx = obid();
-    constexpr int T_IN = (DM / 64) * (8192 / 64), T_OUT = (DI / 64) * (DM / 64), T_L = T_IN + T_OUT;
-    for (int t = bx; t < DEPTH * T_L; t += G) {
-        const int l = t / T_L, u = t % T_L, slot = l >> 1; const bool fox = (l & 1) == 0;
-        if (u < T_IN) { const float* W = fox ? p.fox_w_in + (size_t)slot * DM * FOXC : p.sb_w_in + (size_t)slot * DM * SBC;
-            transpose_tile(W, fox ? FOXC : SBC, DM, win + (size_t)l * 8192 * DM, (u % (DM / 64)) * 64, (u / (DM / 64)) * 64, (float*)lds); }
-        else { const int uu = u - T_IN; const float* W = (fox ? p.fox_w_out : p.sb_w_out) + (size_t)slot * DI * DM;
-            transpose_tile(W, DM, DI, wout + (size_t)l * DM * DI, (uu % (DI / 64)) * 64, (uu / (DI / 64)) * 64, (float*)lds); }
-    }
-    row_phase(p.x, nullptr, xb, logf2, nullptr, nullptr, p.fox_w_in, p.fox_b_f, 0, MTOT, lds);
-}
-__device__ __forceinline__ void ph_inproj(const Params& p, int hf, int l, unsigned char* lds) {
-    WS_PTRS(p); const int G = ogrid(), bx = obid(); const bool fox = (l & 1) == 0;
-    if (fox && bx < BH * NH) { const int b = bx / NH, h = bx % NH;
-        cumsum_seq(logf2 + ((size_t)(hf * BH + b) * SEQ) * 16 + h, cum + (size_t)bx * SEQ, (float*)(lds + LDS_MISC)); }
-    pg8::Gemm g{xb + (size_t)hf * MH * DM, win + (size_t)l * 8192 * DM, MH, 8192, DM}; pg8::StaticOrder S; S.init(MH, 8192, G, bx);
-    pg8::EpiQKVZ E{qkvz, PLANE, QSCALE};
-    pg8::gemm_phase<pg8::EpiQKVZ, pg8::StaticOrder, true, true>((PG8_LAS unsigned char*)lds, g, S, E);
-}
-__device__ __forceinline__ att::BlockRef blk_ref(unsigned short* qkvz, unsigned short* gbuf, const float* cum, int bh, int qb) {
-    const size_t ho = (size_t)bh * SEQ * 128, qo = ho + (size_t)qb * att::QB * 128;
-    att::BlockRef r; r.Q = qkvz + qo; r.K = qkvz + PLANE + ho; r.V = qkvz + 2 * PLANE + ho; r.Z = qkvz + 3 * PLANE + qo;
-    r.G = gbuf + ((size_t)(bh / NH) * SEQ + (size_t)qb * att::QB) * DI + (bh % NH) * 128; r.cum = cum + (size_t)bh * SEQ; r.P0 = qb * att::QB; return r;
-}
-__device__ __forceinline__ void ph_fox(const Params& p, unsigned char* lds) {
-    WS_PTRS(p); const int G = ogrid(), vcu = vcu_of(G, obid());
-    constexpr int NQB = SEQ / att::QB, NX = NQB / 2, TOTAL = BH * NH * NX;
-    int L = vcu; if (L >= TOTAL) return;
-    int pass = 0;
-    att::BlockRef cur = blk_ref(qkvz, gbuf, cum, L / NX, L % NX); att::Seam S;
-    att::fox_prime(cur, (char*)lds, S);
-    for (;;) {
-        const bool more_pass = pass == 0, more_item = L + G < TOTAL, last = !more_pass && !more_item;
-        int passn = pass + 1, Ln = L; if (!more_pass) { passn = 0; Ln = more_item ? L + G : L; }
-        const int xn = Ln % NX; const att::BlockRef nxt = last ? cur : blk_ref(qkvz, gbuf, cum, Ln / NX, passn ? NQB - 1 - xn : xn);
-        att::fox_block(cur, nxt, (char*)lds, S);
-        if (last) break;
-        cur = nxt; pass = passn; L = Ln;
-    }
-}
-__device__ __forceinline__ void ph_sb(const Params& p, unsigned char* lds) {
-    WS_PTRS(p); const int G = ogrid(), vcu = vcu_of(G, obid());
-    constexpr int NQB = SEQ / att::QB, TOTAL = BH * NH * NQB;
-    for (int L = vcu; L < TOTAL; L += G) { const att::BlockRef r = blk_ref(qkvz, gbuf, cum, L / NQB, L % NQB); att::sb_block(r, (char*)lds); }
-}
-__device__ __forceinline__ void ph_outproj(const Params& p, int hf, int l, unsigned char* lds) {
-    WS_PTRS(p); const int G = ogrid(), bx = obid(); const size_t ro = (size_t)hf * MH * DM;
-    pg8::Gemm g{gbuf, wout + (size_t)l * DM * DI, MH, DM, DI}; pg8::StaticOrder S; S.init(MH, DM, G, bx);
-    pg8::EpiRes E{(l == 0 ? p.x : p.out) + ro, p.out + ro, ALPHA};
-    pg8::gemm_phase<pg8::EpiRes, pg8::StaticOrder, true, true>((PG8_LAS unsigned char*)lds, g, S, E);
-}
-__device__ __forceinline__ void ph_rows(const Params& p, int hf, int l, unsigned char* lds) {
-    WS_PTRS(p); const bool nfox = (l + 1 < DEPTH) && (((l + 1) & 1) == 0); const int ns = (l + 1) >> 1;
-    row_phase(p.out, p.out, (l + 1 < DEPTH) ? xb : nullptr, logf2, p.ln_g + l * DM, p.ln_b + l * DM,
-              nfox ? p.fox_w_in + (size_t)ns * DM * FOXC : nullptr, nfox ? p.fox_b_f + ns * NH : nullptr, hf * MH, hf * MH + MH, lds);
 }
 
 
@@ -645,13 +603,125 @@
     __syncthreads();
 }
 
+
+#define WS_PTRS(p) unsigned char* ws = (p).ws; float* logf2 = (float*)(ws + WS_LOGF); float* cum = (float*)(ws + WS_CUM); unsigned short* win = (unsigned short*)(ws + WS_WIN); unsigned short* wout = (unsigned short*)(ws + WS_WOUT); \
+    unsigned short* xb = (unsigned short*)(ws + WS_XB); unsigned short* qkvz = (unsigned short*)(ws + WS_QKVZ); unsigned short* gbuf = (unsigned short*)(ws + WS_G);       \
+    (void)logf2; (void)cum; (void)win; (void)wout; (void)xb; (void)qkvz; (void)gbuf
+constexpr size_t PLANE = (size_t)MH * DI;
+__device__ __forceinline__ int vcu_of(int G, int bx) { return (G % 8 == 0) ? (bx % 8) * (G / 8) + bx / 8 : bx; }
+
+__device__ __forceinline__ void ph_prologue(const Params& p, unsigned char* lds) {
+    WS_PTRS(p); const int G = ogrid(), bx = obid();
+    constexpr int T_IN = (DM / 64) * (8192 / 64), T_OUT = (DI / 64) * (DM / 64), T_L = T_IN + T_OUT;
+    for (int t = bx; t < DEPTH * T_L; t += G) {
+        const int l = t / T_L, u = t % T_L, slot = l >> 1; const bool fox = (l & 1) == 0;
+        if (u < T_IN) { const float* W = fox ? p.fox_w_in + (size_t)slot * DM * FOXC : p.sb_w_in + (size_t)slot * DM * SBC;
+            transpose_tile(W, fox ? FOXC : SBC, DM, win + (size_t)l * 8192 * DM, (u % (DM / 64)) * 64, (u / (DM / 64)) * 64, (float*)lds); }
+        else { const int uu = u - T_IN; const float* W = (fox ? p.fox_w_out : p.sb_w_out) + (size_t)slot * DI * DM;
+            transpose_tile(W, DM, DI, wout + (size_t)l * DM * DI, (uu % (DI / 64)) * 64, (uu / (DI / 64)) * 64, (float*)lds); }
+    }
+    row_phase(p.x, nullptr, xb, logf2, nullptr, nullptr, p.fox_w_in, p.fox_b_f, 0, MTOT, lds);
+}
+__device__ __forceinline__ void ph_inproj(const Params& p, int hf, int l, unsigned char* lds) {
+    WS_PTRS(p); const int G = ogrid(), bx = obid(); const bool fox = (l & 1) == 0;
+    if (fox && bx < BH * NH) { const int b = bx / NH, h = bx % NH;
+        cumsum_seq(logf2 + ((size_t)(hf * BH + b) * SEQ) * 16 + h, cum + (size_t)bx * SEQ, (float*)(lds + LDS_MISC)); }
+    pg8::Gemm g{xb + (size_t)hf * MH * DM, win + (size_t)l * 8192 * DM, MH, 8192, DM}; pg8::StaticOrder S; S.init(MH, 8192, G, bx);
+    pg8::EpiQKVZ E{qkvz, PLANE, QSCALE};
+    pg8::gemm_phase<pg8::EpiQKVZ, pg8::StaticOrder, true, true>((PG8_LAS unsigned char*)lds, g, S, E);
+}
+__device__ __forceinline__ att::BlockRef blk_ref(unsigned short* qkvz, unsigned short* gbuf, const float* cum, int bh, int qb) {
+    const size_t ho = (size_t)bh * SEQ * 128, qo = ho + (size_t)qb * att::QB * 128;
+    static_assert(att::VOFF == PLANE, "plane stride"); att::BlockRef r; r.Q = qkvz + qo; r.K = qkvz + PLANE + ho;
+    r.G = gbuf + ((size_t)(bh / NH) * SEQ + (size_t)qb * att::QB) * DI + (bh % NH) * 128; r.cum = cum + (size_t)bh * SEQ; r.P0 = qb * att::QB; r.j0 = 0; return r;
+}
+constexpr float FOX_T = 36.f;
+constexpr int NROWS = BH * NH * SEQ;
+__device__ __forceinline__ void ph_fox_norms(const Params& p) {
+    WS_PTRS(p); const int tid = otid(), wid = tid >> 6, lane = tid & 63, sub = lane >> 4, c = lane & 15;
+    float* qn = (float*)(ws + WS_QN); float* kn = qn + NROWS; float* dg = kn + NROWS;
+    const int nw = ogrid() * 8;
+    for (int base = (obid() * 8 + wid) * 4; base < NROWS; base += nw * 4) {
+        const int row = base + sub;
+        const att::bf16x8 qv = *(const att::bf16x8*)(qkvz + (size_t)row * 128 + c * 8), kv = *(const att::bf16x8*)(qkvz + PLANE + (size_t)row * 128 + c * 8);
+        float qq = 0.f, kk = 0.f, qk = 0.f;
+#pragma unroll
+        for (int i = 0; i < 8; ++i) { const float a = att::bf2f((unsigned short)qv[i]), b = att::bf2f((unsigned short)kv[i]); qq += a * a; kk += b * b; qk += a * b; }
+#pragma unroll
+        for (int o = 1; o < 16; o <<= 1) { qq += __shfl_xor(qq, o); kk += __shfl_xor(kk, o); qk += __shfl_xor(qk, o); }
+        if (c == 0) { qn[row] = sqrtf(qq) * 1.0001f; kn[row] = sqrtf(kk) * 1.0001f; dg[row] = qk; }
+    }
+}
+__device__ __forceinline__ void ph_fox_jlo(const Params& p) {
+    WS_PTRS(p); const int tid = otid(), wid = tid >> 6, lane = tid & 63;
+    const float* qn = (const float*)(ws + WS_QN); const float* kn = qn + NROWS; const float* dg = kn + NROWS; int* jlo = (int*)(ws + WS_JLO);
+    constexpr int NQB = SEQ / att::QB, NBLK = BH * NH * NQB;
+    for (int id = obid() * 8 + wid; id < NBLK; id += ogrid() * 8) {
+        const int bh = id / NQB, qb = id % NQB, P0 = qb * att::QB; const size_t ro = (size_t)bh * SEQ;
+        float qmax = 0.f, dmin = 1e30f;
+#pragma unroll
+        for (int i = 0; i < 4; ++i) { qmax = fmaxf(qmax, qn[ro + P0 + lane + 64 * i]); dmin = fminf(dmin, dg[ro + P0 + lane + 64 * i]); }
+#pragma unroll
+        for (int o = 32; o >= 1; o >>= 1) { qmax = fmaxf(qmax, __shfl_xor(qmax, o)); dmin = fminf(dmin, __shfl_xor(dmin, o)); }
+        const float cref = cum[ro + P0], thr = dmin - FOX_T - 0.5f;
+        int first = P0;
+        for (int s = lane; s < P0; s += 64) { const float bound = qmax * kn[ro + s] + (cref - cum[ro + s]); if (!(bound < thr)) first = min(first, s); }
+#pragma unroll
+        for (int o = 32; o >= 1; o >>= 1) first = min(first, __shfl_xor(first, o));
+        if (lane == 0) jlo[id] = first / att::KVBLK;
+    }
+}
+__device__ __forceinline__ att::BlockRef fox_item(unsigned short* qkvz, unsigned short* gbuf, const float* cum, const int* jlo, int item) {
+    constexpr int NQB = SEQ / att::QB; const int xq = item >> 7, i = item & 127, bh = xq * 8 + (i & 7), qb = NQB - 1 - (i >> 3);
+    att::BlockRef r = blk_ref(qkvz, gbuf, cum, bh, qb); r.j0 = __builtin_amdgcn_readfirstlane(jlo[bh * NQB + qb]); return r;
+}
+__device__ __forceinline__ void ph_fox(const Params& p, int phase_idx, unsigned char* lds) {
+    WS_PTRS(p); const int* jlo = (const int*)(ws + WS_JLO);
+    static_assert(BH * NH == 64 && SEQ / att::QB == 16, "queue geometry: 8 queues x 8 head-sequences x 16 blocks");
+    att::Queue q; q.ctr = (unsigned*)ws + CW_QUEUE + phase_idx * 128; q.x = (int)(xb_xcc_id() & 7u); q.nperq = 128;
+    volatile int* qw = (volatile int*)(lds + att::LDS_FLAGS + 32);
+    if (otid() == 0) { qw[0] = q.fetch(); qw[1] = q.fetch(); }
+    __syncthreads();
+    int icur = __builtin_amdgcn_readfirstlane(qw[0]), inxt = __builtin_amdgcn_readfirstlane(qw[1]);
+    __syncthreads();
+    if (icur < 0) return;
+    att::BlockRef cur = fox_item(qkvz, gbuf, cum, jlo, icur); att::Seam S;
+    att::fox_prime(cur, (char*)lds, S);
+    for (;;) {
+        const bool last = inxt < 0;
+        const att::BlockRef nxt = last ? cur : fox_item(qkvz, gbuf, cum, jlo, inxt);
+        const int f = att::fox_block(cur, nxt, (char*)lds, S, q);
+        if (last) break;
+        cur = nxt; inxt = f;
+    }
+}
+__device__ __forceinline__ void ph_sb(const Params& p, unsigned char* lds) {
+    WS_PTRS(p); const int G = ogrid(), vcu = vcu_of(G, obid());
+    constexpr int NQB = SEQ / att::QB, TOTAL = BH * NH * NQB;
+    for (int L = vcu; L < TOTAL; L += G) { const att::BlockRef r = blk_ref(qkvz, gbuf, cum, L / NQB, L % NQB); att::sb_block(r, (char*)lds); }
+}
+__device__ __forceinline__ void ph_outproj(const Params& p, int hf, int l, unsigned char* lds) {
+    WS_PTRS(p); const int G = ogrid(), bx = obid(); const size_t ro = (size_t)hf * MH * DM;
+    pg8::Gemm g{gbuf, wout + (size_t)l * DM * DI, MH, DM, DI}; pg8::StaticOrder S; S.init(MH, DM, G, bx);
+    pg8::EpiRes E{(l == 0 ? p.x : p.out) + ro, p.out + ro, ALPHA};
+    pg8::gemm_phase<pg8::EpiRes, pg8::StaticOrder, true, true>((PG8_LAS unsigned char*)lds, g, S, E);
+}
+__device__ __forceinline__ void ph_rows(const Params& p, int hf, int l, unsigned char* lds) {
+    WS_PTRS(p); const bool nfox = (l + 1 < DEPTH) && (((l + 1) & 1) == 0); const int ns = (l + 1) >> 1;
+    row_phase(p.out, p.out, (l + 1 < DEPTH) ? xb : nullptr, logf2, p.ln_g + l * DM, p.ln_b + l * DM,
+              nfox ? p.fox_w_in + (size_t)ns * DM * FOXC : nullptr, nfox ? p.fox_b_f + ns * NH : nullptr, hf * MH, hf * MH + MH, lds);
+}
+
+
 #ifndef N_LAUNCH_MODE
 #define N_LAUNCH_MODE 1
 #endif
 #if N_LAUNCH_MODE == 0
 __global__ void __launch_bounds__(512, 2) k_prologue(Params p) { extern __shared__ __attribute__((aligned(16))) unsigned char lds[]; ph_prologue(p, lds); }
 __global__ void __launch_bounds__(512, 2) k_inproj(Params p, int hf, int l) { extern __shared__ __attribute__((aligned(16))) unsigned char lds[]; ph_inproj(p, hf, l, lds); }
-__global__ void __launch_bounds__(512, 2) k_fox(Params p) { extern __shared__ __attribute__((aligned(16))) unsigned char lds[]; ph_fox(p, lds); }
+__global__ void __launch_bounds__(512, 2) k_foxn(Params p) { ph_fox_norms(p); }
+__global__ void __launch_bounds__(512, 2) k_foxj(Params p) { ph_fox_jlo(p); }
+__global__ void __launch_bounds__(512, 2) k_fox(Params p, int idx) { extern __shared__ __attribute__((aligned(16))) unsigned char lds[]; ph_fox(p, idx, lds); }
 __global__ void __launch_bounds__(512, 2) k_sb(Params p) { extern __shared__ __attribute__((aligned(16))) unsigned char lds[]; ph_sb(p, lds); }
 __global__ void __launch_bounds__(512, 2) k_outproj(Params p, int hf, int l) { extern __shared__ __attribute__((aligned(16))) unsigned char lds[]; ph_outproj(p, hf, l, lds); }
 __global__ void __launch_bounds__(512, 2) k_rows(Params p, int hf, int l) { extern __shared__ __attribute__((aligned(16))) unsigned char lds[]; ph_rows(p, hf, l, lds); }
@@ -669,7 +739,7 @@
 #define REP_SB 1
 #endif
 #define GSYNC() do { for (int rs_ = 0; rs_ < REP_SYNC; ++rs_) { PENV(); xcd_barrier((unsigned*)p.ws, (volatile LAS unsigned*)(lds + LDS_MISC + 512)); } } while (0)
-#define PENV() const Params* pp_ = (const Params*)__builtin_amdgcn_kernarg_segment_ptr(); asm volatile("" : "+s"(pp_)); const Params& p = *pp_
+#define PENV() const __attribute__((address_space(4))) Params* pp_ = (const __attribute__((address_space(4))) Params*)__builtin_amdgcn_kernarg_segment_ptr(); asm volatile("" : "+s"(pp_)); Params p; p.x = pp_->x; p.fox_w_in = pp_->fox_w_in; p.fox_b_f = pp_->fox_b_f; p.fox_w_out = pp_->fox_w_out; p.sb_w_in = pp_->sb_w_in; p.sb_w_out = pp_->sb_w_out; p.ln_g = pp_->ln_g; p.ln_b = pp_->ln_b; p.out = pp_->out; p.ws = pp_->ws
 __global__ void __launch_bounds__(512, 2) fox_sb_mega(Params p_unused) {
     extern __shared__ __attribute__((aligned(16))) unsigned char lds[];
     cg::grid_group grid = cg::this_grid();
@@ -681,9 +751,17 @@
     GSYNC();
     for (int hf = 0; hf < NHALF; ++hf)
         for (int l = 0; l < DEPTH; ++l) {
-            for (int rep = 0; rep < REP_INPROJ; ++rep) { PENV(); ph_inproj(p, hf, l, lds); }
+            { PENV(); ph_inproj(p, hf, l, lds); }
+#if REP_INPROJ == 2
+            { PENV(); ph_inproj(p, hf, l, lds); }
+#endif
             GSYNC();
-            if ((l & 1) == 0) { for (int rep = 0; rep < REP_FOX; ++rep) { PENV(); ph_fox(p, lds); } } else { for (int rep = 0; rep < REP_SB; ++rep) { PENV(); ph_sb(p, lds); } }
+            if ((l & 1) == 0) { { PENV(); ph_fox_norms(p); } GSYNC(); { PENV(); ph_fox_jlo(p); } GSYNC(); { PENV(); ph_fox(p, hf * DEPTH + l, lds); }
+            } else { { PENV(); ph_sb(p, lds); }
+#if REP_SB == 2
+                { PENV(); ph_sb(p, lds); }
+#endif
+            }
             GSYNC();
             { PENV(); ph_outproj(p, hf, l, lds); }
             GSYNC();
@@ -720,15 +798,15 @@
     p.x = (const float*)d_in[0]; p.fox_w_in = (const float*)d_in[1]; p.fox_b_f = (const float*)d_in[2]; p.fox_w_out = (const float*)d_in[3];
     p.sb_w_in = (const float*)d_in[4]; p.sb_w_out = (const float*)d_in[5]; p.ln_g = (const float*)d_in[6]; p.ln_b = (const float*)d_in[7];
     p.out = (float*)d_out; p.ws = (unsigned char*)d_ws;
-#if N_LAUNCH_MODE != 0
-    if (hipMemsetAsync(d_ws, 0, 16384, stream) != hipSuccess) { fprintf(stderr, "kernel_launch: memset failed\n"); return; }
+#if 1
+    if (hipMemsetAsync(d_ws, 0, 32768, stream) != hipSuccess) { fprintf(stderr, "kernel_launch: memset failed\n"); return; }
 #endif
 #if N_LAUNCH_MODE == 0
     k_prologue<<<grid, 512, LDS_TOTAL, stream>>>(p);
     for (int hf = 0; hf < NHALF; ++hf)
         for (int l = 0; l < DEPTH; ++l) {
             k_inproj<<<grid, 512, LDS_TOTAL, stream>>>(p, hf, l);
-            if ((l & 1) == 0) k_fox<<<grid, 512, LDS_TOTAL, stream>>>(p); else k_sb<<<grid, 512, LDS_TOTAL, stream>>>(p);
+            if ((l & 1) == 0) { k_foxn<<<grid, 512, 0, stream>>>(p); k_foxj<<<grid, 512, 0, stream>>>(p); k_fox<<<grid, 512, LDS_TOTAL, stream>>>(p, hf * DEPTH + l); } else k_sb<<<grid, 512, LDS_TOTAL, stream>>>(p);
             k_outproj<<<grid, 512, LDS_TOTAL, stream>>>(p, hf, l);
             k_rows<<<grid, 512, LDS_TOTAL, stream>>>(p, hf, l);
         }
```

New measurement: 4.974 ms. 1.14x faster.
